# Kernel optimization log

Measured on AMD Instinct MI355X. Metric: run time of the kernel, lower is better.

The kernel has to match this reference:

```python
"""YOCO-style hybrid decoder trunk: gated DeltaNet layers, then differential-attention layers sharing one K/V.

Layers [0, DEPTH//2) use gated DeltaNet linear attention (chunked). Each has a combined q/k/v/z/beta/alpha
projection, a causal depthwise conv on q/k/v, L2-normalised q/k, per-head decay and a gated per-head RMSNorm.
The residual stream after the last DeltaNet layer (including its MLP) is projected once to a shared K/V.
Layers [DEPTH//2, DEPTH) use causal NoPE differential attention on that K/V, each with its own query
projection, lambda and sub-LN. Every layer ends with a squared-ReLU MLP. Each sub-layer is post-normalised:
x <- LayerNorm(alpha*x + f(x)).

Input x: (BATCH, SEQ, D_MODEL) float32. Output: (BATCH, SEQ, D_MODEL).
"""
import math
import jax, jax.numpy as jnp
from jax import lax

D_MODEL = 2048
BATCH = 8
SEQ = 4096
DEPTH = 4

N_A_LAYERS = DEPTH // 2
N_B_LAYERS = DEPTH - N_A_LAYERS
GDN_HEADS = 16
GDN_DK = 128
GDN_DV = 128
GDN_QK_WIDTH = GDN_HEADS * GDN_DK
GDN_V_WIDTH = GDN_HEADS * GDN_DV
GDN_CONV_CH = 2 * GDN_QK_WIDTH + GDN_V_WIDTH
GDN_PROJ = GDN_CONV_CH + GDN_V_WIDTH + 2 * GDN_HEADS
CONV_WIDTH = 4
CHUNK = 64
GDN_EPS = 1e-6
DIFF_HEADS = 16
DIFF_DK = D_MODEL // DIFF_HEADS // 2
DIFF_DV = 2 * DIFF_DK
DIFF_Q_WIDTH = 2 * DIFF_HEADS * DIFF_DK
DIFF_V_WIDTH = DIFF_HEADS * DIFF_DV
Q_BLOCK = 128
SUBLN_EPS = 1e-5
D_FF = 4 * D_MODEL
ALPHA = (2 * DEPTH) ** 0.25
BETA = (8 * DEPTH) ** -0.25
LN_EPS = 1e-5


def layer_norm(x, g, b):
    xf = x.astype(jnp.float32)
    mu = jnp.mean(xf, axis=-1, keepdims=True)
    var = jnp.mean(jnp.square(xf - mu), axis=-1, keepdims=True)
    return ((xf - mu) * lax.rsqrt(var + LN_EPS) * g + b).astype(x.dtype)


def rms_norm(x, w, eps):
    xf = x.astype(jnp.float32)
    return (xf * lax.rsqrt(jnp.mean(jnp.square(xf), axis=-1, keepdims=True) + eps) * w).astype(x.dtype)


def l2_normalize(x):
    xf = x.astype(jnp.float32)
    return xf * lax.rsqrt(jnp.sum(jnp.square(xf), axis=-1, keepdims=True) + GDN_EPS)


def causal_conv_silu(u, w):
    S = u.shape[1]
    K = w.shape[0]
    up = jnp.pad(u, ((0, 0), (K - 1, 0), (0, 0)))
    y = up[:, 0:S] * w[0]
    for j in range(1, K):
        y = y + up[:, j:j + S] * w[j]
    return jax.nn.silu(y)


def gated_delta_rule_chunked(q, k, v, g, beta):
    """q,k: [B,H,S,dk] (unit-norm k, scaled q); v: [B,H,S,dv]; g (log decay), beta: [B,H,S].
    Recurrence S_t = exp(g_t) S_{t-1} (I - beta_t k_t k_t^T) + beta_t k_t v_t^T, o_t = S_t^T q_t."""
    B, H, S, dk = q.shape
    dv = v.shape[-1]
    N = S // CHUNK
    q = q.reshape(B, H, N, CHUNK, dk)
    k = k.reshape(B, H, N, CHUNK, dk)
    v = v.reshape(B, H, N, CHUNK, dv)
    beta = beta.reshape(B, H, N, CHUNK)
    g = jnp.cumsum(g.reshape(B, H, N, CHUNK), axis=-1)
    causal = jnp.tril(jnp.ones((CHUNK, CHUNK), dtype=bool))
    strict = jnp.tril(jnp.ones((CHUNK, CHUNK), dtype=bool), k=-1)
    decay = jnp.exp(jnp.where(causal, g[..., :, None] - g[..., None, :], -jnp.inf))
    k_beta = k * beta[..., None]
    lower = jnp.where(strict, jnp.einsum('bhnid,bhnjd->bhnij', k_beta, k) * decay, 0.0)
    tri = lower + jnp.eye(CHUNK, dtype=lower.dtype)
    rhs = jnp.concatenate([v * beta[..., None], k_beta * jnp.exp(g)[..., None]], axis=-1)
    sol = lax.linalg.triangular_solve(tri, rhs, left_side=True, lower=True, unit_diagonal=True)
    u, w = sol[..., :dv], sol[..., dv:]
    attn_intra = jnp.einsum('bhnid,bhnjd->bhnij', q, k) * decay

    def step(state, inp):
        q_n, k_n, u_n, w_n, g_n, a_n = inp
        v_new = u_n - jnp.einsum('bhck,bhkv->bhcv', w_n, state)
        o = (jnp.einsum('bhck,bhkv->bhcv', q_n * jnp.exp(g_n)[..., None], state)
             + jnp.einsum('bhij,bhjv->bhiv', a_n, v_new))
        g_last = g_n[..., -1]
        state = (state * jnp.exp(g_last)[..., None, None]
                 + jnp.einsum('bhck,bhcv->bhkv', k_n * jnp.exp(g_last[..., None] - g_n)[..., None], v_new))
        return state, o

    to_front = lambda t: jnp.moveaxis(t, 2, 0)
    xs = (to_front(q), to_front(k), to_front(u), to_front(w), to_front(g), to_front(attn_intra))
    state0 = jnp.zeros((B, H, dk, dv), jnp.float32)
    _, o = lax.scan(step, state0, xs)
    return jnp.moveaxis(o, 0, 2).reshape(B, H, S, dv)


def gated_deltanet(x, w_in, conv_w, a_log, dt_bias, norm_w, w_out):
    B, S, _ = x.shape
    p = x @ w_in
    qkv = causal_conv_silu(p[..., :GDN_CONV_CH], conv_w)
    z = p[..., GDN_CONV_CH:GDN_CONV_CH + GDN_V_WIDTH]
    b = p[..., GDN_CONV_CH + GDN_V_WIDTH:GDN_CONV_CH + GDN_V_WIDTH + GDN_HEADS]
    a = p[..., GDN_CONV_CH + GDN_V_WIDTH + GDN_HEADS:]
    q = l2_normalize(qkv[..., :GDN_QK_WIDTH].reshape(B, S, GDN_HEADS, GDN_DK)) * (GDN_DK ** -0.5)
    k = l2_normalize(qkv[..., GDN_QK_WIDTH:2 * GDN_QK_WIDTH].reshape(B, S, GDN_HEADS, GDN_DK))
    v = qkv[..., 2 * GDN_QK_WIDTH:].reshape(B, S, GDN_HEADS, GDN_DV).astype(jnp.float32)
    beta = jax.nn.sigmoid(b.astype(jnp.float32))
    g = -jnp.exp(a_log.astype(jnp.float32)) * jax.nn.softplus(a.astype(jnp.float32) + dt_bias.astype(jnp.float32))
    tr = lambda t: jnp.swapaxes(t, 1, 2)
    o = gated_delta_rule_chunked(tr(q), tr(k), tr(v), tr(g), tr(beta))
    o = jnp.swapaxes(o, 1, 2).astype(x.dtype)
    o = rms_norm(o, norm_w, GDN_EPS) * jax.nn.silu(z.reshape(B, S, GDN_HEADS, GDN_DV))
    return o.reshape(B, S, GDN_V_WIDTH) @ w_out


def shared_kv(x, w_kv):
    B, S, _ = x.shape
    kv = x @ w_kv
    k = kv[..., :DIFF_Q_WIDTH].reshape(B, S, DIFF_HEADS, 2, DIFF_DK).transpose(0, 2, 3, 1, 4)
    v = kv[..., DIFF_Q_WIDTH:].reshape(B, S, DIFF_HEADS, DIFF_DV).transpose(0, 2, 1, 3)
    return k, v


def diff_attention(x, w_q, lam_params, subln_w, w_o, k_sh, v_sh, lambda_init):
    B, S, _ = x.shape
    nb = S // Q_BLOCK
    q = (x @ w_q).reshape(B, S, DIFF_HEADS, 2, DIFF_DK).transpose(0, 2, 3, 1, 4)
    qb = q.reshape(B, DIFF_HEADS, 2, nb, Q_BLOCK, DIFF_DK).transpose(3, 0, 1, 2, 4, 5)
    lp = lam_params.astype(jnp.float32)
    lam = jnp.exp(jnp.sum(lp[0] * lp[1])) - jnp.exp(jnp.sum(lp[2] * lp[3])) + lambda_init
    k_pos = jnp.arange(S)
    scale = DIFF_DK ** -0.5

    def block(args):
        q_i, i = args
        s = jnp.einsum('bhcqd,bhckd->bhcqk', q_i, k_sh).astype(jnp.float32) * scale
        q_pos = i * Q_BLOCK + jnp.arange(Q_BLOCK)
        s = jnp.where(k_pos[None, :] <= q_pos[:, None], s, -jnp.inf)
        p = jax.nn.softmax(s, axis=-1)
        attn = p[:, :, 0] - lam * p[:, :, 1]
        return jnp.einsum('bhqk,bhkv->bhqv', attn.astype(v_sh.dtype), v_sh)

    o = lax.map(block, (qb, jnp.arange(nb)))
    o = o.transpose(1, 2, 0, 3, 4).reshape(B, DIFF_HEADS, S, DIFF_DV)
    o = rms_norm(o, subln_w, SUBLN_EPS) * (1.0 - lambda_init)
    return o.transpose(0, 2, 1, 3).reshape(B, S, DIFF_V_WIDTH) @ w_o


def sq_relu_mlp(x, w_up, w_down):
    return jnp.square(jax.nn.relu(x @ w_up)) @ w_down


def setup_inputs(seed: int = 0) -> dict:
    key = jax.random.key(seed)
    ks = jax.random.split(key, 16)
    nrm = lambda k, shape, scale: jax.random.normal(k, shape, jnp.float32) * scale
    x = nrm(ks[0], (BATCH, SEQ, D_MODEL), 1.0)
    gdn_w_in = nrm(ks[1], (N_A_LAYERS, D_MODEL, GDN_PROJ), D_MODEL ** -0.5)
    gdn_conv_w = nrm(ks[2], (N_A_LAYERS, CONV_WIDTH, GDN_CONV_CH), CONV_WIDTH ** -0.5)
    gdn_a_log = jnp.log(jax.random.uniform(ks[3], (N_A_LAYERS, GDN_HEADS), jnp.float32, 1.0, 16.0))
    dt = jnp.exp(jax.random.uniform(ks[4], (N_A_LAYERS, GDN_HEADS), jnp.float32, math.log(1e-3), math.log(1e-1)))
    gdn_dt_bias = dt + jnp.log(-jnp.expm1(-dt))
    gdn_norm_w = 1.0 + nrm(ks[5], (N_A_LAYERS, GDN_DV), 0.02)
    gdn_w_out = nrm(ks[6], (N_A_LAYERS, GDN_V_WIDTH, D_MODEL), GDN_V_WIDTH ** -0.5 * BETA)
    diff_w_q = nrm(ks[7], (N_B_LAYERS, D_MODEL, DIFF_Q_WIDTH), D_MODEL ** -0.5)
    diff_lambda = nrm(ks[8], (N_B_LAYERS, 4, DIFF_DK), 0.1)
    diff_subln_w = 1.0 + nrm(ks[9], (N_B_LAYERS, DIFF_DV), 0.02)
    diff_w_o = nrm(ks[10], (N_B_LAYERS, DIFF_V_WIDTH, D_MODEL), DIFF_V_WIDTH ** -0.5 * BETA)
    shared_w_kv = nrm(ks[11], (D_MODEL, DIFF_Q_WIDTH + DIFF_V_WIDTH), D_MODEL ** -0.5)
    mlp_w_up = nrm(ks[12], (DEPTH, D_MODEL, D_FF), D_MODEL ** -0.5)
    mlp_w_down = nrm(ks[13], (DEPTH, D_FF, D_MODEL), D_FF ** -0.5 * BETA)
    ln_g = 1.0 + nrm(ks[14], (DEPTH, 2, D_MODEL), 0.02)
    ln_b = nrm(ks[15], (DEPTH, 2, D_MODEL), 0.02)
    return {"x": x, "gdn_w_in": gdn_w_in, "gdn_conv_w": gdn_conv_w, "gdn_a_log": gdn_a_log,
            "gdn_dt_bias": gdn_dt_bias, "gdn_norm_w": gdn_norm_w, "gdn_w_out": gdn_w_out,
            "diff_w_q": diff_w_q, "diff_lambda": diff_lambda, "diff_subln_w": diff_subln_w,
            "diff_w_o": diff_w_o, "shared_w_kv": shared_w_kv, "mlp_w_up": mlp_w_up,
            "mlp_w_down": mlp_w_down, "ln_g": ln_g, "ln_b": ln_b}


def reference(x, gdn_w_in, gdn_conv_w, gdn_a_log, gdn_dt_bias, gdn_norm_w, gdn_w_out,
              diff_w_q, diff_lambda, diff_subln_w, diff_w_o, shared_w_kv, mlp_w_up,
              mlp_w_down, ln_g, ln_b):
    k_sh = None
    v_sh = None
    for l in range(DEPTH):
        if l < N_A_LAYERS:
            h = gated_deltanet(x, gdn_w_in[l], gdn_conv_w[l], gdn_a_log[l], gdn_dt_bias[l],
                               gdn_norm_w[l], gdn_w_out[l])
        else:
            j = l - N_A_LAYERS
            lambda_init = 0.8 - 0.6 * math.exp(-0.3 * l)
            h = diff_attention(x, diff_w_q[j], diff_lambda[j], diff_subln_w[j], diff_w_o[j],
                               k_sh, v_sh, lambda_init)
        x = layer_norm(ALPHA * x + h, ln_g[l, 0], ln_b[l, 0])
        x = layer_norm(ALPHA * x + sq_relu_mlp(x, mlp_w_up[l], mlp_w_down[l]), ln_g[l, 1], ln_b[l, 1])
        if l == N_A_LAYERS - 1:
            k_sh, v_sh = shared_kv(x, shared_w_kv)
    return x
```

## Files before the change

kernel.hip:

```cpp
#include <hip/hip_runtime.h>
#include <hip/hip_bf16.h>
#include <cstdio>
#include <cstdint>
#include <cmath>

namespace pg8 {
#define PG8_LAS __attribute__((address_space(3)))
typedef unsigned short bf16_t;
typedef short bf16x8 __attribute__((ext_vector_type(8)));
typedef float f32x4 __attribute__((ext_vector_type(4)));
typedef unsigned u32x4 __attribute__((ext_vector_type(4)));
constexpr int BM = 256, BK = 64, HALF = 128, HTB = HALF * BK * 2  , STAGE_BYTES = 8 * HTB, NXCD = 8, WGM = 8;

__host__ __device__ __forceinline__ int lds_byte(int r, int c) { const int st = (r >> 4) * 2 + (c >> 5), rr = r & 15, cc = c & 31, ob = rr * 64 + cc * 2; return st * 1024 + (ob ^ (((ob >> 9) & 1) << 5)); }
__host__ __device__ __forceinline__ void stage_rc(int b, int& R, int& C) { const int st = b / 1024, sb = b % 1024, swz = sb ^ (((sb >> 9) & 1) << 5); R = (st >> 1) * 16 + swz / 64; C = (st & 1) * 32 + (swz % 64) / 2; }
__host__ __device__ __forceinline__ int perm32(int rho) { const int n = rho >> 4, i = rho & 15; return 8 * (i >> 2) + 4 * n + (i & 3); }

struct Unit { int pm, pn; };
struct Gemm { const bf16_t* A; const bf16_t* Bt; int M, N, K, lda; };

struct StaticOrder {
    int nM, nN, nwg, G, c;
    __host__ __device__ void init(int M, int N, int G_, int c_) { nM = M / BM; nN = N / BM; nwg = nM * nN; G = G_; c = c_; }
    __host__ __device__ bool next(int i, Unit& u) const {
        const long L = (long)i * G + c; if (L >= nwg) return false;
        int wgid = (int)L; { const int q = nwg / NXCD, r = nwg % NXCD, xcd = wgid % NXCD, off = wgid / NXCD; wgid = (xcd < r ? xcd * (q + 1) : r * (q + 1) + (xcd - r) * q) + off; }
        const int nig = WGM * nN, gid = wgid / nig, fm = gid * WGM, gsz = (nM - fm) < WGM ? (nM - fm) : WGM;
        u.pm = fm + ((wgid % nig) % gsz); u.pn = (wgid % nig) / gsz; return true;
    }
    __device__ __forceinline__ void a_ready(const Unit&) const {}
    __device__ __forceinline__ void done(const Unit&) const {}
};

__device__ __forceinline__ unsigned cvt_pk_bf16(float lo, float hi) { unsigned r; asm volatile("v_cvt_pk_bf16_f32 %0, %1, %2" : "=v"(r) : "v"(lo), "v"(hi)); return r; }

template <int ACT> struct EpiStore {
    static constexpr bool PERM = true, AFTER_DRAIN = false;
    bf16_t* O; int ldc; int split_cols; size_t split_stride; int scale_tile; float scale0; bf16_t* halo;
    __device__ __forceinline__ void operator()(const f32x4 (&acc)[2][2][4][2], const Unit& u, int wr, int wc, int fr, int fq) const {
        const int row0 = u.pm * BM + wr * 64 + fr; int colt = u.pn * BM; bf16_t* base = O;
        int t = 0; if (split_cols) { t = colt / split_cols; base += (size_t)t * split_stride; colt -= t * split_cols; }
        const float sc = (t == scale_tile) ? scale0 : 1.f;
        const int col0 = colt + wc * 32 + 8 * fq;
#pragma unroll
        for (int ai = 0; ai < 2; ++ai)
#pragma unroll
            for (int m = 0; m < 4; ++m) { const int row = row0 + ai * HALF + m * 16; bf16_t* rowp = base + (size_t)row * ldc + col0;
#pragma unroll
                for (int bj = 0; bj < 2; ++bj) { f32x4 v0 = acc[ai][bj][m][0], v1 = acc[ai][bj][m][1];
                    if (ACT == 1) {
#pragma unroll
                        for (int e = 0; e < 4; ++e) { const float a = fmaxf(v0[e], 0.f), b = fmaxf(v1[e], 0.f); v0[e] = a * a; v1[e] = b * b; } }
                    v0 = v0 * sc; v1 = v1 * sc; u32x4 w; w.x = cvt_pk_bf16(v0[0], v0[1]); w.y = cvt_pk_bf16(v0[2], v0[3]); w.z = cvt_pk_bf16(v1[0], v1[1]); w.w = cvt_pk_bf16(v1[2], v1[3]);
                    *(u32x4*)(rowp + bj * HALF) = w;
                    if (halo != nullptr && m == 3 && fr >= 13) { const int c = col0 + bj * HALF; if (c < 6144) *(u32x4*)(halo + ((size_t)(row >> 6) * 3 + (fr - 13)) * 6144 + c) = w; }
                } }
    }
};
struct EpiResid {
    static constexpr bool PERM = false, AFTER_DRAIN = false;
    const float* yin; float* yout; const float* mu; const float* rstd; const float* g; const float* b; int ldc; float alpha;
    __device__ __forceinline__ void operator()(const f32x4 (&acc)[2][2][4][2], const Unit& u, int wr, int wc, int fr, int fq) const {
        const int row0 = u.pm * BM + wr * 64 + fr; const int col0 = u.pn * BM + wc * 32 + 4 * fq;
        f32x4 gv[2][2], bv[2][2];
#pragma unroll
        for (int bj = 0; bj < 2; ++bj)
#pragma unroll
            for (int n = 0; n < 2; ++n) { gv[bj][n] = *(const f32x4*)(g + col0 + bj * HALF + n * 16); bv[bj][n] = *(const f32x4*)(b + col0 + bj * HALF + n * 16); }
#pragma unroll
        for (int ai = 0; ai < 2; ++ai)
#pragma unroll
            for (int m = 0; m < 4; ++m) { const int row = row0 + ai * HALF + m * 16; const float mr = mu[row], rs = rstd[row]; const size_t off = (size_t)row * ldc + col0;
#pragma unroll
                for (int bj = 0; bj < 2; ++bj)
#pragma unroll
                    for (int n = 0; n < 2; ++n) { const f32x4 yv = *(const f32x4*)(yin + off + bj * HALF + n * 16);
                        const f32x4 xv = ((yv - mr) * rs) * gv[bj][n] + bv[bj][n];
                        *(f32x4*)(yout + off + bj * HALF + n * 16) = xv * alpha + acc[ai][bj][m][n]; }
                if (m & 1) asm volatile("" ::: "memory"); }
    }
};

template <class Epi, class Sched, bool ALIGN_EPI = false, bool SP2 = false>
__device__ __forceinline__ void gemm_phase(PG8_LAS unsigned char* lds, const Gemm g, const Sched& S, const Epi& E) {
    int tid_ = threadIdx.x; asm volatile("" : "+v"(tid_));
    const int tid = tid_, wid = __builtin_amdgcn_readfirstlane(tid >> 6), lane = tid & 63, wr = wid >> 2, wc = wid & 3, fr = lane & 15, fq = lane >> 4;
    const int K = g.K, nt = K / BK, lda = g.lda;
    unsigned voffA[2], voffB[2];
#pragma unroll
    for (int i = 0; i < 2; ++i) { int R, C; stage_rc(tid * 16 + i * 8192, R, C); const int Rb = Epi::PERM ? ((R & ~31) + perm32(R & 31)) : R;
        voffA[i] = (unsigned)(R * lda + C) * 2u; voffB[i] = (unsigned)(Rb * K + C) * 2u; }
    const size_t kstep = (size_t)(BK * 2);
    const size_t hA = (size_t)HALF * lda * 2, hB = (size_t)HALF * K * 2;
    const size_t tA = 2 * hA, tB = 2 * hB;
    const unsigned ldsw = (unsigned)wid * 1024u;
    const int aoff = lds_byte(wr * 64 + fr, fq * 8), boff = lds_byte(wc * 32 + fr, fq * 8);
#define PG8_SA(b, h) (((b) * 2 + (h)) * HTB)
#define PG8_SB(b, h) ((4 + (b) * 2 + (h)) * HTB)
#define PG8_STAGE(bufoff, gbase, voff) do { _Pragma("unroll") for (int _i = 0; _i < 2; ++_i) \
        __builtin_amdgcn_global_load_lds((const unsigned*)((const char*)(gbase) + (voff)[_i]), (PG8_LAS unsigned*)(lds + (bufoff) + ldsw + _i * 8192), 16, 0, 0); } while (0)
#define PG8_LDA(dst, b, h) do { _Pragma("unroll") for (int m = 0; m < 4; ++m) _Pragma("unroll") for (int k = 0; k < 2; ++k) dst[m][k] = *(const PG8_LAS bf16x8*)(lds + PG8_SA(b, h) + aoff + m * 2048 + k * 1024); } while (0)
#define PG8_LDB(dst, b, h) do { _Pragma("unroll") for (int n = 0; n < 2; ++n) _Pragma("unroll") for (int k = 0; k < 2; ++k) dst[n][k] = *(const PG8_LAS bf16x8*)(lds + PG8_SB(b, h) + boff + n * 2048 + k * 1024); } while (0)
#define PG8_MMA(ai, bj, At, Bt) do { __builtin_amdgcn_s_setprio(1); _Pragma("unroll") for (int m = 0; m < 4; ++m) _Pragma("unroll") for (int n = 0; n < 2; ++n) _Pragma("unroll") for (int k = 0; k < 2; ++k) \
        acc[ai][bj][m][n] = __builtin_amdgcn_mfma_f32_16x16x32_bf16(Bt[n][k], At[m][k], acc[ai][bj][m][n], 0, 0, 0); __builtin_amdgcn_s_setprio(0); } while (0)
#define PG8_WAIT_V(n) asm volatile("s_waitcnt vmcnt(" #n ")" ::: "memory")
#define PG8_WAIT_L(n) asm volatile("s_waitcnt lgkmcnt(" #n ")" ::: "memory")
#define PG8_BAR __builtin_amdgcn_s_barrier()
#define PG8_SCHED __builtin_amdgcn_sched_barrier(0)
    Unit cur, nxt; int ui = 0;
    if (!S.next(0, cur)) return;
    f32x4 acc[2][2][4][2];
#pragma unroll
    for (int a = 0; a < 2; ++a)
#pragma unroll
        for (int b = 0; b < 2; ++b)
#pragma unroll
            for (int m = 0; m < 4; ++m)
#pragma unroll
                for (int n = 0; n < 2; ++n) acc[a][b][m][n] = (f32x4){0.f, 0.f, 0.f, 0.f};
    bf16x8 At[4][2], B0[2][2], B1[2][2];
    const char* cA = (const char*)g.A + (size_t)cur.pm * tA; const char* cB = (const char*)g.Bt + (size_t)cur.pn * tB;
    S.a_ready(cur);
    if constexpr (SP2) {
        PG8_STAGE(PG8_SB(0, 0), cB, voffB); PG8_STAGE(PG8_SB(0, 1), cB + hB, voffB); PG8_STAGE(PG8_SA(0, 0), cA, voffA); PG8_STAGE(PG8_SA(0, 1), cA + hA, voffA);
        if (wr == 1) PG8_BAR;
        PG8_WAIT_V(2); PG8_BAR;
        PG8_STAGE(PG8_SB(1, 0), cB + kstep, voffB); PG8_STAGE(PG8_SA(1, 0), cA + kstep, voffA); PG8_STAGE(PG8_SB(1, 1), cB + hB + kstep, voffB);
        PG8_WAIT_V(6); PG8_BAR;
    } else {
        PG8_STAGE(PG8_SB(0, 0), cB, voffB); PG8_STAGE(PG8_SA(0, 0), cA, voffA); PG8_STAGE(PG8_SB(0, 1), cB + hB, voffB); PG8_STAGE(PG8_SA(0, 1), cA + hA, voffA);
        if (wr == 1) PG8_BAR;
        PG8_WAIT_V(4); PG8_BAR;
        PG8_STAGE(PG8_SB(1, 0), cB + kstep, voffB); PG8_STAGE(PG8_SA(1, 0), cA + kstep, voffA); PG8_STAGE(PG8_SB(1, 1), cB + hB + kstep, voffB);
        PG8_WAIT_V(6); PG8_BAR;
    }
    for (;;) {
        const bool has_next = S.next(ui + 1, nxt);
        const char* nA = has_next ? (const char*)g.A + (size_t)nxt.pm * tA : cA; const char* nB = has_next ? (const char*)g.Bt + (size_t)nxt.pn * tB : cB;
        for (int t = 0; t < nt; t += 2) {
            const bool last = (t == nt - 2);
            const char* a1 = cA + (size_t)(t + 1) * kstep;
            const char* a2 = last ? nA : cA + (size_t)(t + 2) * kstep; const char* b2 = last ? nB : cB + (size_t)(t + 2) * kstep;
            const char* a3 = a2 + kstep; const char* b3 = b2 + kstep;
            if (last && has_next) S.a_ready(nxt);
            if constexpr (SP2) {
            PG8_LDB(B0, 0, 0); PG8_LDB(B1, 0, 1); PG8_SCHED; PG8_LDA(At, 0, 0); PG8_STAGE(PG8_SA(1, 1), a1 + hA, voffA);
            PG8_WAIT_V(8); PG8_WAIT_L(0); PG8_BAR; PG8_MMA(0, 0, At, B0); PG8_MMA(0, 1, At, B1); PG8_BAR; PG8_SCHED;
            PG8_LDA(At, 0, 1); PG8_STAGE(PG8_SB(0, 0), b2, voffB); PG8_STAGE(PG8_SB(0, 1), b2 + hB, voffB); PG8_STAGE(PG8_SA(0, 0), a2, voffA);
            PG8_WAIT_V(8); PG8_WAIT_L(0); PG8_BAR; PG8_MMA(1, 0, At, B0); PG8_MMA(1, 1, At, B1); PG8_BAR; PG8_SCHED;
            PG8_LDB(B0, 1, 0); PG8_LDB(B1, 1, 1); PG8_SCHED; PG8_LDA(At, 1, 0); PG8_STAGE(PG8_SA(0, 1), a2 + hA, voffA);
            PG8_WAIT_V(8); PG8_WAIT_L(0); PG8_BAR; PG8_MMA(0, 0, At, B0); PG8_MMA(0, 1, At, B1); PG8_BAR; PG8_SCHED;
            PG8_LDA(At, 1, 1); PG8_STAGE(PG8_SB(1, 0), b3, voffB); PG8_STAGE(PG8_SB(1, 1), b3 + hB, voffB); PG8_STAGE(PG8_SA(1, 0), a3, voffA);
            PG8_WAIT_V(8); PG8_WAIT_L(0); PG8_BAR; PG8_MMA(1, 0, At, B0); PG8_MMA(1, 1, At, B1); PG8_BAR; PG8_SCHED;
            } else {
            PG8_LDB(B0, 0, 0); PG8_SCHED; PG8_LDA(At, 0, 0); PG8_STAGE(PG8_SA(1, 1), a1 + hA, voffA);
            PG8_WAIT_L(8); PG8_BAR; PG8_WAIT_L(0); PG8_MMA(0, 0, At, B0); PG8_BAR; PG8_SCHED;
            PG8_LDB(B1, 0, 1); PG8_STAGE(PG8_SB(0, 0), b2, voffB);
            PG8_BAR; PG8_WAIT_L(0); PG8_MMA(0, 1, At, B1); PG8_BAR;
            PG8_LDA(At, 0, 1); PG8_STAGE(PG8_SA(0, 0), a2, voffA);
            PG8_BAR; PG8_WAIT_L(0); PG8_MMA(1, 0, At, B0); PG8_BAR; PG8_SCHED;
            PG8_STAGE(PG8_SB(0, 1), b2 + hB, voffB);
            PG8_WAIT_V(6); PG8_BAR; PG8_MMA(1, 1, At, B1); PG8_BAR;
            PG8_LDB(B0, 1, 0); PG8_SCHED; PG8_LDA(At, 1, 0); PG8_STAGE(PG8_SA(0, 1), a2 + hA, voffA);
            PG8_WAIT_L(8); PG8_BAR; PG8_WAIT_L(0); PG8_MMA(0, 0, At, B0); PG8_BAR; PG8_SCHED;
            PG8_LDB(B1, 1, 1); PG8_STAGE(PG8_SB(1, 0), b3, voffB);
            PG8_BAR; PG8_WAIT_L(0); PG8_MMA(0, 1, At, B1); PG8_BAR;
            PG8_LDA(At, 1, 1); PG8_STAGE(PG8_SA(1, 0), a3, voffA);
            PG8_BAR; PG8_WAIT_L(0); PG8_MMA(1, 0, At, B0); PG8_BAR; PG8_SCHED;
            PG8_STAGE(PG8_SB(1, 1), b3 + hB, voffB);
            PG8_WAIT_V(6); PG8_BAR; PG8_MMA(1, 1, At, B1); PG8_BAR;
            }
        }
        if constexpr (ALIGN_EPI) { if (wr == 0) PG8_BAR; }
        if constexpr (!Epi::AFTER_DRAIN) { E(acc, cur, wr, wc, fr, fq); S.done(cur); }
        if (!has_next) break;
#pragma unroll
        for (int a = 0; a < 2; ++a)
#pragma unroll
            for (int b = 0; b < 2; ++b)
#pragma unroll
                for (int m = 0; m < 4; ++m)
#pragma unroll
                    for (int n = 0; n < 2; ++n) acc[a][b][m][n] = (f32x4){0.f, 0.f, 0.f, 0.f};
        cur = nxt; cA = nA; cB = nB; ++ui;
        if constexpr (ALIGN_EPI) { if (wr == 1) PG8_BAR; }
    }
    PG8_WAIT_V(0);
    if constexpr (!ALIGN_EPI) { if (wr == 0) PG8_BAR; }
    PG8_BAR;
#undef PG8_SA
#undef PG8_SB
#undef PG8_STAGE
#undef PG8_LDA
#undef PG8_LDB
#undef PG8_MMA
#undef PG8_WAIT_V
#undef PG8_WAIT_L
#undef PG8_BAR
#undef PG8_SCHED
}
}
#include <hip/hip_bf16.h>
namespace attn_body {
using bf16=__hip_bfloat16;
using bf16x8=__attribute__((ext_vector_type(8)))short;
using s16x4=__attribute__((ext_vector_type(4)))short;
using f32x16=__attribute__((ext_vector_type(16)))float;
using u32x4=__attribute__((ext_vector_type(4)))unsigned;
constexpr int BATCH=8,SEQ=4096,D=64,DM=2048;
constexpr int NW=8,QBLK=32,QB=QBLK*NW,KVBLK=64,NQB=SEQ/QB;
constexpr int ATTN_PITCH=DM, ATTN_UNIT_ROWS=QB;
__device__ __forceinline__ int crow(int r,int hi){return (r&3)+8*(r>>2)+4*hi;}
#define SBAR() __builtin_amdgcn_sched_barrier(0)
__device__ __forceinline__ void cmask(f32x16&p0,f32x16&p1,int jb,int qrel,int hi){
  const float NEG=-INFINITY; int kb=64*jb+4*hi;
  #pragma unroll
  for(int r=0;r<16;++r){int kv=kb+(r&3)+8*(r>>2); if(kv>qrel)p0[r]=NEG; if(kv+32>qrel)p1[r]=NEG;}
}

constexpr int NSLOT=3, SLOTB=8192;
constexpr int LDS_K=0, LDS_V=NSLOT*SLOTB, LDS_WS=2*NSLOT*SLOTB, LDS_OST=LDS_WS+NW*64*4, LDS_BYTES=LDS_OST+NW*4096;
constexpr float C2=0.125f*1.4426950408889634f;
__device__ __forceinline__ void glds16(const void*gsrc,unsigned lds_dst){unsigned keep;
  asm volatile("s_mov_b32 %0, m0\n\ts_mov_b32 m0, %2\n\ts_nop 0\n\tglobal_load_lds_dwordx4 %1, off\n\ts_mov_b32 m0, %0":"=&s"(keep):"v"(gsrc),"s"(lds_dst):"memory");}
__device__ __forceinline__ float max3f(float a,float b,float c){float r;asm("v_max3_f32 %0, %1, %2, %3":"=v"(r):"v"(a),"v"(b),"v"(c));return r;}
__device__ __forceinline__ float max2f(float a,float b){float r;asm("v_max_f32_e32 %0, %1, %2":"=v"(r):"v"(a),"v"(b));return r;}
__device__ __forceinline__ float fadd_s(float a,float b){float r;asm("v_add_f32_e32 %0, %1, %2":"=v"(r):"v"(a),"v"(b));return r;}
__device__ __forceinline__ float fsub_s(float a,float b){float r;asm("v_sub_f32_e32 %0, %1, %2":"=v"(r):"v"(a),"v"(b));return r;}
typedef float f32x2_t __attribute__((ext_vector_type(2))); typedef __bf16 bf16x2_t __attribute__((ext_vector_type(2)));
__device__ __forceinline__ unsigned cvtpk_s(float lo,float hi){f32x2_t v={lo,hi};bf16x2_t b=__builtin_convertvector(v,bf16x2_t);return __builtin_bit_cast(unsigned,b);}
#define WAIT_BAR(N) asm volatile("s_waitcnt vmcnt(" #N ") lgkmcnt(0)\n\ts_barrier":::"memory")

__device__ __forceinline__ void qkt(f32x16&p0,f32x16&p1,const char*Kslot,const bf16x8*qr,const f32x16&negm,int r32,int hi){
  const char*kb=Kslot+hi*1024+r32*16;
  #pragma unroll
  for(int d0=0;d0<4;++d0){
    const bf16x8 b0=*reinterpret_cast<const bf16x8*>(kb+d0*2048);
    const bf16x8 b1=*reinterpret_cast<const bf16x8*>(kb+d0*2048+512);
    if(d0==0){p0=__builtin_amdgcn_mfma_f32_32x32x16_bf16(b0,qr[0],negm,0,0,0);p1=__builtin_amdgcn_mfma_f32_32x32x16_bf16(b1,qr[0],negm,0,0,0);}
    else{p0=__builtin_amdgcn_mfma_f32_32x32x16_bf16(b0,qr[d0],p0,0,0,0);p1=__builtin_amdgcn_mfma_f32_32x32x16_bf16(b1,qr[d0],p1,0,0,0);}}
}
typedef __attribute__((address_space(3))) const char* lds_cptr;
typedef short v4i16_t __attribute__((ext_vector_type(4)));
__device__ __forceinline__ void kload8(bf16x8*kf,lds_cptr kp){
  kf[0]=*(const __attribute__((address_space(3))) bf16x8*)(kp);      kf[1]=*(const __attribute__((address_space(3))) bf16x8*)(kp+512);
  kf[2]=*(const __attribute__((address_space(3))) bf16x8*)(kp+2048); kf[3]=*(const __attribute__((address_space(3))) bf16x8*)(kp+2560);
  kf[4]=*(const __attribute__((address_space(3))) bf16x8*)(kp+4096); kf[5]=*(const __attribute__((address_space(3))) bf16x8*)(kp+4608);
  kf[6]=*(const __attribute__((address_space(3))) bf16x8*)(kp+6144); kf[7]=*(const __attribute__((address_space(3))) bf16x8*)(kp+6656);
}
__device__ __forceinline__ void kload2(bf16x8*kf,lds_cptr kp,int j){ kf[2*j]=*(const __attribute__((address_space(3))) bf16x8*)(kp+j*2048); kf[2*j+1]=*(const __attribute__((address_space(3))) bf16x8*)(kp+j*2048+512); }
__device__ __forceinline__ s16x4 vtr(lds_cptr p){ return __builtin_bit_cast(s16x4,__builtin_amdgcn_ds_read_tr16_b64_v4i16((__attribute__((address_space(3))) v4i16_t*)p)); }
__device__ __forceinline__ float rowmax(const f32x16&p0,const f32x16&p1){
  float a=max3f(p0[0],p0[1],p1[0]),b=max3f(p0[2],p0[3],p1[1]);a=max3f(a,p1[2],p1[3]);
  #pragma unroll
  for(int r=4;r<16;r+=4){a=max3f(a,p0[r],p0[r+1]);b=max3f(b,p0[r+2],p0[r+3]);a=max3f(a,p1[r],p1[r+1]);b=max3f(b,p1[r+2],p1[r+3]);}
  const float m=max2f(a,b);
  auto rr=__builtin_amdgcn_permlane32_swap(__float_as_uint(m),__float_as_uint(m),false,false);
  return max2f(__uint_as_float(rr[0]),__uint_as_float(rr[1]));
}
__device__ __forceinline__ void pv(f32x16*o,int vb,bf16x8 pa0,bf16x8 pa1,bf16x8 pa2,bf16x8 pa3){
  #pragma unroll
  for(int d0=0;d0<2;++d0){s16x4 lo[4],hi[4];
    #pragma unroll
    for(int ks=0;ks<4;++ks){
      asm volatile("ds_read_b64_tr_b16 %0,%1 offset:%c2":"=&v"(lo[ks]):"v"(vb),"i"(d0*4096+ks*1024):"memory");
      asm volatile("ds_read_b64_tr_b16 %0,%1 offset:%c2":"=&v"(hi[ks]):"v"(vb),"i"(d0*4096+ks*1024+512):"memory");}
    asm volatile("s_waitcnt lgkmcnt(0)":::"memory");SBAR();
    #define PK(k) (bf16x8){lo[k][0],lo[k][1],lo[k][2],lo[k][3],hi[k][0],hi[k][1],hi[k][2],hi[k][3]}
    o[d0]=__builtin_amdgcn_mfma_f32_32x32x16_bf16(pa0,PK(0),o[d0],0,0,0);
    o[d0]=__builtin_amdgcn_mfma_f32_32x32x16_bf16(pa1,PK(1),o[d0],0,0,0);
    o[d0]=__builtin_amdgcn_mfma_f32_32x32x16_bf16(pa2,PK(2),o[d0],0,0,0);
    o[d0]=__builtin_amdgcn_mfma_f32_32x32x16_bf16(pa3,PK(3),o[d0],0,0,0);
    #undef PK
  }
}

#ifndef ATTN_STORE16
#define ATTN_STORE16(p,v) (*(u32x4*)(p)=(v))
#endif
template<int THRL> __device__ __forceinline__ void attn_unit(int b,int qkcol,int vcol,int ocol,int qb,const bf16*Q,const bf16*__restrict__ K,const bf16*__restrict__ V,bf16*O,char*shm){
  int tid_=threadIdx.x; asm volatile("":"+v"(tid_));
  const int tid=tid_,lane=tid&63,r32=lane&31,hi=lane>>5; const int wid=__builtin_amdgcn_readfirstlane(tid>>6);
  const long rowbase=(long)b*SEQ; const int q0=qb*QB;
  const bf16*Qw=Q+(rowbase+q0+wid*QBLK)*DM+qkcol;
  const bf16*Kh=K+rowbase*DM+qkcol,*Vh=V+rowbase*DM+vcol;
  const unsigned lds0=(unsigned)(uintptr_t)shm;
  float*wsf=(float*)(shm+LDS_WS)+wid*64;
  const bf16*ksrc=Kh+(long)lane*DM+wid*8;
  const bf16*vsrc=Vh+(long)(16*(wid&3)+(lane>>2))*DM+(wid>>2)*32+(lane&3)*8;
  const unsigned kdst=lds0+LDS_K+wid*1024, vdst=lds0+LDS_V+wid*1024;
  #define DMA_K(t,slot) glds16(ksrc+(long)(t)*KVBLK*DM,(unsigned)__builtin_amdgcn_readfirstlane(kdst+(slot)))
  #define DMA_V(t,slot) glds16(vsrc+(long)(t)*KVBLK*DM,(unsigned)__builtin_amdgcn_readfirstlane(vdst+(slot)))
  const int vb0=(int)(lds0+LDS_V)+((lane>>4)&1)*32+(lane&3)*8+(4*hi+((lane&15)>>2))*64;
  const char*Kbase=shm+LDS_K; bf16x8 kf[8];
  const lds_cptr shm3=(lds_cptr)shm; const lds_cptr kp0=shm3+LDS_K+hi*1024+r32*16; const lds_cptr vp0=shm3+LDS_V+((lane>>4)&1)*32+(lane&3)*8+(4*hi+((lane&15)>>2))*64;
  const int NT=(q0+QB)/KVBLK;
  DMA_K(0,0);DMA_V(0,0);DMA_K(1,SLOTB);
  bf16x8 qr[4];
  #pragma unroll
  for(int d0=0;d0<4;++d0)qr[d0]=*reinterpret_cast<const bf16x8*>(&Qw[(long)r32*DM+d0*16+hi*8]);
  float mhat=0.f,l_reg=0.f;f32x16 o[2];o[0]=f32x16{};o[1]=f32x16{};f32x16 negm=f32x16{};asm volatile("":"+v"(negm));
  const int qrel=wid*QBLK+r32;
  #define CMASK(P0,P1,t) do{int jb_=(t)-(NT-4); if(jb_>=0)cmask(P0,P1,jb_,qrel,hi);}while(0)
  bool resc=false;
  #define START(P0,P1) do{ const float rm=rowmax(P0,P1); resc=false; \
    { const float dl=rm; mhat=fadd_s(mhat,dl); \
      _Pragma("unroll") for(int r=0;r<16;++r){P0[r]=fsub_s(P0[r],dl);P1[r]=fsub_s(P1[r],dl);} \
      _Pragma("unroll") for(int r=0;r<16;++r)negm[r]=-mhat; asm volatile("":"+v"(negm)); } \
    _Pragma("unroll") for(int r=0;r<16;++r)P0[r]=__builtin_amdgcn_exp2f(P0[r]); }while(0)
  #define RESC() do{ if(resc){ asm volatile("s_waitcnt lgkmcnt(0)":::"memory"); \
      _Pragma("unroll") for(int d_=0;d_<2;++d_) _Pragma("unroll") for(int r=0;r<16;++r)o[d_][r]*=wsf[crow(r,hi)]; } }while(0)
  f32x16 pA0,pA1,pB0,pB1;
  int sl_prev=0,sl_cur=0,sl_next=SLOTB;
  #define ROT() do{sl_prev=sl_cur;sl_cur=sl_next;sl_next=(sl_next==(NSLOT-1)*SLOTB)?0:sl_next+SLOTB;}while(0)
  DMA_K(2,2*SLOTB);
  WAIT_BAR(3);
  qkt(pA0,pA1,Kbase,qr,negm,r32,hi);asm volatile("s_nop 15\n\ts_nop 7":"+v"(pA0),"+v"(pA1));CMASK(pA0,pA1,0);
  START(pA0,pA1);
  _Pragma("unroll") for(int r=0;r<16;++r)pA1[r]=__builtin_amdgcn_exp2f(pA1[r]);
  WAIT_BAR(0);
  DMA_K(3,0);DMA_V(1,SLOTB);
  ROT();
  kload8(kf,kp0+sl_cur);
  WAIT_BAR(2);
  s16x4 vlo[8],vhi[8]; u32x4 pw0,pw1,pw2,pw3;
  #define PKW(P,B) cvtpk_s(P[B],P[B+1])
  #define PAF(k) __builtin_bit_cast(bf16x8,pw##k)
  #define VFR(i) (bf16x8){vlo[i][0],vlo[i][1],vlo[i][2],vlo[i][3],vhi[i][0],vhi[i][1],vhi[i][2],vhi[i][3]}
  #define PIN(x) asm volatile("":"+v"(x))
  #define MX3(a,b,c) __builtin_fmaxf(__builtin_fmaxf((a),(b)),(c))
  #define GAPA(MF,A0,A1,A2,A3,W0,W1,PW) do{ MF; sacc+=A0; sacc+=A1; sacc+=A2; sacc+=A3; PIN(sacc); W0; W1; PIN(PW); SBAR(); }while(0)
  #define EX(v) __builtin_amdgcn_exp2f(v)
  #define GAPB(MF,X,B) do{ MF; X[B]=EX(X[B]); X[B+1]=EX(X[B+1]); X[B+2]=EX(X[B+2]); X[B+3]=EX(X[B+3]); PIN(X); SBAR(); }while(0)
  #define VRD(i) do{ vlo[i]=vtr(vp_+(((i)>>2)*4096+((i)&3)*1024)); vhi[i]=vtr(vp_+(((i)>>2)*4096+((i)&3)*1024+512)); }while(0)
  #define KRD(G,j) do{ if(G){ kload2(kf,kp0+sl_next,j); SBAR(); } }while(0)
  #define STEP(C0,C1,P0,P1,t,GK,GV,GL) do{ SBAR(); \
    const lds_cptr vp_=vp0+sl_prev; \
    VRD(0); SBAR(); float sacc=(P0[0]+P0[1]); \
    GAPA(C0=__builtin_amdgcn_mfma_f32_32x32x16_bf16(kf[0],qr[0],negm,0,0,0), P0[2],P0[3],P0[4],P0[5],     pw0[0]=PKW(P0,0), pw0[1]=PKW(P0,2), pw0); \
    VRD(4); SBAR(); GAPA(C1=__builtin_amdgcn_mfma_f32_32x32x16_bf16(kf[1],qr[0],negm,0,0,0), P0[6],P0[7],P0[8],P0[9],     pw0[2]=PKW(P0,4), pw0[3]=PKW(P0,6), pw0); \
    VRD(1); SBAR(); GAPA(C0=__builtin_amdgcn_mfma_f32_32x32x16_bf16(kf[2],qr[1],C0,0,0,0),   P0[10],P0[11],P0[12],P0[13], pw1[0]=PKW(P0,8), pw1[1]=PKW(P0,10), pw1); \
    VRD(5); SBAR(); GAPA(C1=__builtin_amdgcn_mfma_f32_32x32x16_bf16(kf[3],qr[1],C1,0,0,0),   P0[14],P0[15],P1[0],P1[1],   pw1[2]=PKW(P0,12),pw1[3]=PKW(P0,14), pw1); \
    VRD(2); SBAR(); GAPA(C0=__builtin_amdgcn_mfma_f32_32x32x16_bf16(kf[4],qr[2],C0,0,0,0),   P1[2],P1[3],P1[4],P1[5],     pw2[0]=PKW(P1,0), pw2[1]=PKW(P1,2), pw2); \
    VRD(6); SBAR(); GAPA(C1=__builtin_amdgcn_mfma_f32_32x32x16_bf16(kf[5],qr[2],C1,0,0,0),   P1[6],P1[7],P1[8],P1[9],     pw2[2]=PKW(P1,4), pw2[3]=PKW(P1,6), pw2); \
    VRD(3); SBAR(); GAPA(C0=__builtin_amdgcn_mfma_f32_32x32x16_bf16(kf[6],qr[3],C0,0,0,0),   P1[10],P1[11],P1[12],P1[13], pw3[0]=PKW(P1,8), pw3[1]=PKW(P1,10), pw3); \
    VRD(7); SBAR(); GAPA(C1=__builtin_amdgcn_mfma_f32_32x32x16_bf16(kf[7],qr[3],C1,0,0,0),   P1[14],P1[15],0.f,0.f,       pw3[2]=PKW(P1,12),pw3[3]=PKW(P1,14), pw3); \
    l_reg+=sacc; \
    if(GK){DMA_K((t)+3,sl_cur);} if(GV){DMA_V((t)+1,sl_next);} \
    CMASK(C0,C1,t); \
    { float a=MX3(C0[0],C0[1],C1[0]),b=MX3(C0[2],C0[3],C1[1]); a=MX3(a,C1[2],C1[3]); \
      _Pragma("unroll") for(int r=4;r<16;r+=4){a=MX3(a,C0[r],C0[r+1]);b=MX3(b,C0[r+2],C0[r+3]);a=MX3(a,C1[r],C1[r+1]);b=MX3(b,C1[r+2],C1[r+3]);} \
      float rm=__builtin_fmaxf(a,b); { auto rr=__builtin_amdgcn_permlane32_swap(__float_as_uint(rm),__float_as_uint(rm),false,false); rm=__builtin_fmaxf(__uint_as_float(rr[0]),__uint_as_float(rr[1])); } \
      resc=false; \
      if(__builtin_expect(__any(rm>(float)THRL),0)){ const float dl=__builtin_fmaxf(rm,0.f); mhat+=dl; \
        _Pragma("unroll") for(int r=0;r<16;++r){C0[r]-=dl;C1[r]-=dl;} \
        _Pragma("unroll") for(int r=0;r<16;++r)negm[r]=-mhat; asm volatile("":"+v"(negm)); \
        const float f=__builtin_amdgcn_exp2f(-dl); l_reg*=f; if(hi==0)wsf[r32]=f; resc=true; } } \
    SBAR(); \
    GAPB(o[0]=__builtin_amdgcn_mfma_f32_32x32x16_bf16(PAF(0),VFR(0),o[0],0,0,0), C0,0); \
    GAPB(o[1]=__builtin_amdgcn_mfma_f32_32x32x16_bf16(PAF(0),VFR(4),o[1],0,0,0), C0,4); \
    KRD(GL,0); GAPB(o[0]=__builtin_amdgcn_mfma_f32_32x32x16_bf16(PAF(1),VFR(1),o[0],0,0,0), C0,8); \
    KRD(GL,1); GAPB(o[1]=__builtin_amdgcn_mfma_f32_32x32x16_bf16(PAF(1),VFR(5),o[1],0,0,0), C0,12); \
    KRD(GL,2); GAPB(o[0]=__builtin_amdgcn_mfma_f32_32x32x16_bf16(PAF(2),VFR(2),o[0],0,0,0), C1,0); \
    KRD(GL,3); GAPB(o[1]=__builtin_amdgcn_mfma_f32_32x32x16_bf16(PAF(2),VFR(6),o[1],0,0,0), C1,4); \
    GAPB(o[0]=__builtin_amdgcn_mfma_f32_32x32x16_bf16(PAF(3),VFR(3),o[0],0,0,0), C1,8); \
    GAPB(o[1]=__builtin_amdgcn_mfma_f32_32x32x16_bf16(PAF(3),VFR(7),o[1],0,0,0), C1,12); \
    }while(0)
  int t=1;
  #undef CMASK
  #define CMASK(P0,P1,t) do{}while(0)
  for(;t+5<NT;t+=2){
    STEP(pB0,pB1,pA0,pA1,t,true,true,true);     WAIT_BAR(2); RESC(); ROT();
    STEP(pA0,pA1,pB0,pB1,t+1,true,true,true);   WAIT_BAR(2); RESC(); ROT();
  }
  #undef CMASK
  #define CMASK(P0,P1,t) do{int jb_=(t)-(NT-4); if(jb_>=0)cmask(P0,P1,jb_,qrel,hi);}while(0)
  #define ENDW(tt) do{ if((tt)+3<NT){WAIT_BAR(2);} else if((tt)+2<NT){WAIT_BAR(1);} else {WAIT_BAR(0);} }while(0)
  for(;t+1<NT;t+=2){
    STEP(pB0,pB1,pA0,pA1,t,(t+3<NT),(t+1<NT),(t+1<NT));       ENDW(t);   RESC(); ROT();
    STEP(pA0,pA1,pB0,pB1,t+1,(t+4<NT),(t+2<NT),(t+2<NT));     ENDW(t+1); RESC(); ROT();
  }
  STEP(pB0,pB1,pA0,pA1,NT-1,false,false,false); RESC();
  { float sacc=pB0[0]+pB0[1]; _Pragma("unroll") for(int r=2;r<16;++r)sacc+=pB0[r]; _Pragma("unroll") for(int r=0;r<16;++r)sacc+=pB1[r]; l_reg+=sacc;
    pw0=(u32x4){PKW(pB0,0),PKW(pB0,2),PKW(pB0,4),PKW(pB0,6)};pw1=(u32x4){PKW(pB0,8),PKW(pB0,10),PKW(pB0,12),PKW(pB0,14)};pw2=(u32x4){PKW(pB1,0),PKW(pB1,2),PKW(pB1,4),PKW(pB1,6)};pw3=(u32x4){PKW(pB1,8),PKW(pB1,10),PKW(pB1,12),PKW(pB1,14)};
    SBAR(); pv(o,vb0+sl_cur,PAF(0),PAF(1),PAF(2),PAF(3)); }
  #undef PKW
  #undef PAF
  #undef VFR
  #undef PIN
  #undef MX3
  #undef GAPA
  #undef GAPB
  #undef EX
  #undef VRD
  #undef KRD
  #undef STEP
  #undef ENDW
  {auto rr=__builtin_amdgcn_permlane32_swap(__float_as_uint(l_reg),__float_as_uint(l_reg),false,false);l_reg=__uint_as_float(rr[0])+__uint_as_float(rr[1]);}
  if(hi==0)wsf[32+r32]=l_reg;asm volatile("s_waitcnt lgkmcnt(0)":::"memory");
  float rli[16];
  #pragma unroll
  for(int r=0;r<16;++r)rli[r]=__builtin_amdgcn_rcpf(wsf[32+crow(r,hi)]);
  bf16*Ow=O+(rowbase+q0+wid*QBLK)*DM+ocol;
  { bf16*stg=(bf16*)(shm+LDS_OST)+wid*2048;
    #pragma unroll
    for(int r=0;r<16;++r){const int orow=crow(r,hi);
      #pragma unroll
      for(int d0=0;d0<2;++d0)stg[orow*64+d0*32+r32]=__float2bfloat16(o[d0][r]*rli[r]);}
    asm volatile("s_waitcnt lgkmcnt(0)":::"memory");
    #pragma unroll
    for(int i=0;i<4;++i){const int row=i*8+(lane>>3),ch=lane&7; const u32x4 v=*(const u32x4*)(stg+row*64+ch*8); ATTN_STORE16(Ow+(long)row*DM+ch*8,v);} }
  asm volatile("s_waitcnt lgkmcnt(0)\n\ts_barrier":::"memory");
  #undef DMA_K
  #undef DMA_V
  #undef CMASK
  #undef START
  #undef RESC
  #undef ROT
}
constexpr int ATTN_LDS_BYTES=LDS_BYTES;
struct AttnTensors { const bf16* Q; const bf16* K; const bf16* V; bf16* O0; bf16* O1; };
struct AttnUnit { int b, h, c, e, qb; };
struct StaticOrder {
  int vcu, G;
  __device__ __forceinline__ explicit StaticOrder(int grid,int block):vcu((grid%8==0)?(block%8)*(grid/8)+block/8:block),G(grid){}
  __device__ __forceinline__ bool next(int i,AttnUnit&u)const{ const int per=32; const int trip=vcu+(i/per)*G; if(trip>=BATCH*16*2)return false; const int j=i%per;
    u.b=trip>>5; u.h=(trip>>1)&15; u.c=trip&1; u.e=j>>4; u.qb=15-(j&15); return true; }
  __device__ __forceinline__ void a_ready(const AttnUnit&)const{}
  __device__ __forceinline__ void done(const AttnUnit&)const{}
};
template<class Sched,int THRL=8> __device__ __forceinline__ void attn_phase(char*lds,const AttnTensors&T,const Sched&S){
  AttnUnit u;
  for(int i=0;S.next(i,u);++i){ S.a_ready(u); attn_unit<THRL>(u.b,u.h*128+u.c*64,u.h*128+u.e*64,u.h*128+u.e*64,u.qb,T.Q,T.K,T.V,u.c?T.O1:T.O0,lds); S.done(u); }
}
#undef SBAR
#undef WAIT_BAR
}

constexpr int NWAVES = 8;
#ifndef MK_PER_PHASE
#define MK_PER_PHASE 0
#endif

constexpr int BATCH = 8, SEQ = 4096, DMODEL = 2048, MROWS = BATCH * SEQ, DFF = 8192, NHEADS = 16, HD = 128;
constexpr int GDN_PROJ = 8224, GDN_MAIN = 8192, CONVC = 6144, NCG = MROWS / 64;
constexpr float ALPHA_RES = 1.6817928305074292f;
constexpr float LN_EPS = 1e-5f, GDN_EPS = 1e-6f, SUBLN_EPS = 1e-5f;
constexpr int N_PHASES = 39;

constexpr size_t MiB = 1u << 20;
constexpr size_t WS_CTL = 0, CTL_ZERO_BYTES = 1 * MiB;
constexpr size_t WS_ONES = 1 * MiB, WS_ZEROS = WS_ONES + 8192, WS_MU = WS_ONES + 65536, WS_RSTD = WS_MU + 131072;
constexpr size_t WS_BETA = 2 * MiB, WS_G = 4 * MiB;
constexpr size_t WS_HALO = 9 * MiB;
constexpr size_t WS_WA = 27 * MiB, WS_WB = 60 * MiB;
constexpr size_t WS_ATTN = 27 * MiB;
constexpr size_t WS_XB = 92 * MiB;
constexpr size_t WS_Y = 220 * MiB;
constexpr size_t WS_R1 = 476 * MiB;
constexpr size_t WS_END = 988 * MiB;
constexpr size_t QTR = 128 * MiB;
constexpr int CW_TMO = 0;
constexpr int CW_BAR = 4096;

constexpr int RING_OFF = 0, RING_BYTES = 131072;
constexpr int LDSCTL_OFF = RING_BYTES, MISC_OFF = LDSCTL_OFF + 320;
constexpr int LDS_BYTES = 147456;
static_assert(MISC_OFF + 128 <= LDS_BYTES, "LDS map");

#define GAS __attribute__((address_space(1)))
#define LAS __attribute__((address_space(3)))
typedef unsigned short bf16;
typedef unsigned v4u __attribute__((ext_vector_type(4)));
typedef unsigned v2u __attribute__((ext_vector_type(2)));
typedef float f32x4 __attribute__((ext_vector_type(4)));
typedef float f32x16 __attribute__((ext_vector_type(16)));
typedef short bf16x8 __attribute__((ext_vector_type(8)));
typedef GAS unsigned gu32;
typedef GAS unsigned long long gu64;
#define RLX_AGENT __ATOMIC_RELAXED, __HIP_MEMORY_SCOPE_AGENT
#define LDS_WAIT() asm volatile("s_waitcnt lgkmcnt(0)" ::: "memory")
#define VM_WAIT() asm volatile("s_waitcnt vmcnt(0)" ::: "memory")
#define WG_BAR() asm volatile("s_waitcnt lgkmcnt(0)\n\ts_barrier" ::: "memory")
__device__ __forceinline__ unsigned f2bf(float f) { unsigned u = __builtin_bit_cast(unsigned, f); return (u + 0x7fffu + ((u >> 16) & 1u)) >> 16; }
__device__ __forceinline__ unsigned pk2(float lo, float hi) { return f2bf(lo) | (f2bf(hi) << 16); }
__device__ __forceinline__ float bflo(unsigned w) { return __builtin_bit_cast(float, w << 16); }
__device__ __forceinline__ float bfhi(unsigned w) { return __builtin_bit_cast(float, w & 0xffff0000u); }
__device__ __forceinline__ float bf2f(bf16 h) { return __builtin_bit_cast(float, (unsigned)h << 16); }
__device__ __forceinline__ float fast_exp(float x) { return __builtin_amdgcn_exp2f(x * 1.4426950408889634f); }
__device__ __forceinline__ float silu_f(float x) { return x * __builtin_amdgcn_rcpf(1.f + __expf(-x)); }

#define XB_TMO      128
#define XB_XCNT(j)  (256  + 64 * (j))
#define XB_XSUB(j)  (1280 + 64 * (j))
#define XB_XGEN(j)  (2304 + 64 * (j))
#define XB_TOP      3328
#define XB_TOPGEN   3392
#define XCD_BAR_WORDS 3456
#define XB_SPIN_CAP (1u << 18)

__device__ __forceinline__ unsigned xb_ld(unsigned* p)              { return __hip_atomic_load(p, __ATOMIC_RELAXED, __HIP_MEMORY_SCOPE_AGENT); }
__device__ __forceinline__ unsigned xb_add(unsigned* p, unsigned v) { return __hip_atomic_fetch_add(p, v, __ATOMIC_RELAXED, __HIP_MEMORY_SCOPE_AGENT); }
__device__ __forceinline__ unsigned xb_xcc_id() { return (unsigned)__builtin_amdgcn_s_getreg((3 << 11) | 20) & 0xFu; }
#define XB_SPIN(cond, bar) do { unsigned _sp = 0; while (cond) { __builtin_amdgcn_s_sleep(1); \
    if ((++_sp & 255u) == 0u) { if (xb_ld(&(bar)[XB_TMO])) break; if (_sp > XB_SPIN_CAP) { atomicAdd(&(bar)[XB_TMO], 1u); break; } } } } while (0)

struct XcdBarrier {
    unsigned* bar; unsigned x;
    volatile LAS unsigned* st;
};
__device__ __forceinline__ XcdBarrier xcd_barrier_post(unsigned* bar, volatile LAS unsigned* st) {
    XcdBarrier b; b.bar = bar; b.x = xb_xcc_id(); b.st = st;
    if (threadIdx.x == 0) (void)xb_add(&bar[XB_XCNT(b.x)], 1u);
    return b;
}
__device__ __forceinline__ void xcd_barrier_complete(unsigned* bar, unsigned x, unsigned& nloc, unsigned& nx) {
    const unsigned G = gridDim.x * gridDim.y * gridDim.z;
    unsigned sum, cnt, mine, sp = 0u;
    for (;;) {
        sum = 0u; cnt = 0u; mine = 0u;
#pragma unroll
        for (unsigned j = 0; j < 16; ++j) { const unsigned c = xb_ld(&bar[XB_XCNT(j)]); sum += c; cnt += (c > 0u) ? 1u : 0u; mine = (j == x) ? c : mine; }
        if (sum == G) break;
        __builtin_amdgcn_s_sleep(1);
        if ((++sp & 255u) == 0u) { if (xb_ld(&bar[XB_TMO])) break; if (sp > XB_SPIN_CAP) { atomicAdd(&bar[XB_TMO], 1u); break; } }
    }
    nloc = mine > 0u ? mine : 1u; nx = cnt > 0u ? cnt : 1u;
}
__device__ __forceinline__ void xcd_barrier(const XcdBarrier& b) {
    asm volatile("s_waitcnt vmcnt(0)" ::: "memory");
    __syncthreads();
    if (threadIdx.x == 0) {
        unsigned* bar = b.bar;
        __builtin_amdgcn_s_waitcnt(0);
        unsigned nloc = b.st[0], nx = b.st[1];
        if (nloc == 0u) { xcd_barrier_complete(bar, b.x, nloc, nx); b.st[0] = nloc; b.st[1] = nx; }
        const unsigned old = xb_add(&bar[XB_XSUB(b.x)], 1u);
        const unsigned gen = old / nloc;
        if (old + 1u == (gen + 1u) * nloc) {
            __builtin_amdgcn_fence(__ATOMIC_RELEASE, "agent");
            asm volatile("s_waitcnt vmcnt(0)" ::: "memory");
            const unsigned og = xb_add(&bar[XB_TOP], 1u);
            const unsigned tg = og / nx;
            if (og + 1u == (tg + 1u) * nx) xb_add(&bar[XB_TOPGEN], 1u);
            else XB_SPIN(xb_ld(&bar[XB_TOPGEN]) == tg, bar);
            __builtin_amdgcn_fence(__ATOMIC_ACQUIRE, "agent");
            xb_add(&bar[XB_XGEN(b.x)], 1u);
            asm volatile("s_waitcnt vmcnt(0)" ::: "memory");
        } else {
            XB_SPIN(xb_ld(&bar[XB_XGEN(b.x)]) == gen, bar);
            __builtin_amdgcn_fence(__ATOMIC_ACQUIRE, "agent");
            asm volatile("s_waitcnt vmcnt(0)" ::: "memory");
        }
    }
    __syncthreads();
}

__device__ __forceinline__ float wave_sum(float v) {
#pragma unroll
    for (int o = 1; o < 64; o <<= 1) v += __shfl_xor(v, o);
    return v;
}
__device__ __forceinline__ float sum16(float v) {
    v += __shfl_xor(v, 1); v += __shfl_xor(v, 2); v += __shfl_xor(v, 4); v += __shfl_xor(v, 8); return v;
}
__device__ __forceinline__ void transpose_item(const float* W, int K, int ldw, int n_begin, int nblk, bf16* WT, int row_off, LAS float* scr, int item, int lane) {
    const int kb = item / nblk, nb = item % nblk, k0 = 64 * kb, n0 = 32 * nb;
#pragma unroll 8
    for (int i = 0; i < 32; ++i) { const int kk = 2 * i + (lane >> 5); scr[kk * 33 + (lane & 31)] = W[(size_t)(k0 + kk) * ldw + n_begin + n0 + (lane & 31)]; }
    LDS_WAIT(); asm volatile("" ::: "memory");
    const int c = lane & 7;
#pragma unroll
    for (int j = 0; j < 4; ++j) { const int n = (lane >> 3) + 8 * j; const LAS float* s = scr + (8 * c) * 33 + n;
        v4u o; o.x = pk2(s[0 * 33], s[1 * 33]); o.y = pk2(s[2 * 33], s[3 * 33]); o.z = pk2(s[4 * 33], s[5 * 33]); o.w = pk2(s[6 * 33], s[7 * 33]);
        *(GAS v4u*)(WT + (size_t)(row_off + n0 + n) * K + k0 + 8 * c) = o; }
    LDS_WAIT(); asm volatile("" ::: "memory");
}
__device__ __forceinline__ void convert_w(LAS unsigned char* lds, int gw, int NGW, int wave, int lane, const float* W, int K, int ldw, int n_begin, int ncols, bf16* WT, int row_off) {
    LAS float* scr = (LAS float*)(lds + RING_OFF + wave * 16384);
    const int nblk = ncols / 32, nitems = (K / 64) * nblk;
    for (int it = gw; it < nitems; it += NGW) transpose_item(W, K, ldw, n_begin, nblk, WT, row_off, scr, it, lane);
}
__device__ __forceinline__ void row_to_bf16(const float* xrow, bf16* orow, int lane) {
    const GAS f32x4* xr = (const GAS f32x4*)xrow + lane; GAS v2u* o8 = (GAS v2u*)orow + lane;
#pragma unroll
    for (int j = 0; j < 8; ++j) { const f32x4 v = xr[64 * j]; v2u w; w.x = pk2(v.x, v.y); w.y = pk2(v.z, v.w); o8[64 * j] = w; }
}
__device__ __forceinline__ void ln_row(const float* yrow, const float* g, const float* b, float* mu, float* rstd, bf16* xbrow, float* outrow, int lane) {
    const GAS f32x4* yr = (const GAS f32x4*)yrow + lane;
    f32x4 v[8]; float s = 0.f;
#pragma unroll
    for (int j = 0; j < 8; ++j) { v[j] = yr[64 * j]; s += (v[j].x + v[j].y) + (v[j].z + v[j].w); }
    const float mean = wave_sum(s) * (1.f / DMODEL); float s2 = 0.f;
#pragma unroll
    for (int j = 0; j < 8; ++j) { v[j] = v[j] - mean; s2 += (v[j].x * v[j].x + v[j].y * v[j].y) + (v[j].z * v[j].z + v[j].w * v[j].w); }
    const float rs = 1.f / sqrtf(wave_sum(s2) * (1.f / DMODEL) + LN_EPS);
    if (lane == 0) { *mu = mean; *rstd = rs; }
    const GAS f32x4* gr = (const GAS f32x4*)g + lane; const GAS f32x4* br = (const GAS f32x4*)b + lane;
#pragma unroll
    for (int j = 0; j < 8; ++j) { const f32x4 o = (v[j] * rs) * gr[64 * j] + br[64 * j];
        if (xbrow) { v2u w; w.x = pk2(o.x, o.y); w.y = pk2(o.z, o.w); ((GAS v2u*)xbrow + lane)[64 * j] = w; }
        if (outrow) ((GAS f32x4*)outrow + lane)[64 * j] = o; }
}
#define MFMA32(a, b, c) __builtin_amdgcn_mfma_f32_32x32x16_bf16((a), (b), (c), 0, 0, 0)

__device__ __forceinline__ void ba_proj(const bf16* xb, const bf16* wt  , const float* a_log, const float* dt_bias, float* beta, float* g, int gw, int NGW, int lane) {
    const int r32 = lane & 31, hi = lane >> 5;
    for (int wu = gw; wu < MROWS / 32; wu += NGW) {
        const bf16* ap = xb + (size_t)(wu * 32 + r32) * DMODEL + 8 * hi; const bf16* bp = wt + (size_t)(GDN_MAIN + r32) * DMODEL + 8 * hi;
        f32x16 acc = {};
#pragma unroll 1
        for (int s0 = 0; s0 < DMODEL / 16; s0 += 8) {
            bf16x8 a[8], b[8];
#pragma unroll
            for (int s = 0; s < 8; ++s) { a[s] = *(const bf16x8*)(ap + (s0 + s) * 16); b[s] = *(const bf16x8*)(bp + (s0 + s) * 16); }
#pragma unroll
            for (int s = 0; s < 8; ++s) acc = MFMA32(a[s], b[s], acc);
        }
        const int j = r32 & 15; const float al = -__expf(a_log[j]), db = dt_bias[j];
#pragma unroll
        for (int r = 0; r < 16; ++r) { const int t = wu * 32 + (r & 3) + 8 * (r >> 2) + 4 * hi; const float v = acc[r];
            if (r32 < 16) beta[(size_t)t * 16 + j] = __builtin_amdgcn_rcpf(1.f + __expf(-v));
            else { const float z = v + db; const float sp = z > 20.f ? z : log1pf(__expf(z)); g[(size_t)t * 16 + j] = al * sp; } }
    }
}

constexpr int G2_TS = 136;
constexpr int G2_AS = 68, G2_A = 0, G2_GC = G2_A + 64 * G2_AS * 4, G2_BT = G2_GC + 256, G2_Q = G2_BT + 256, G2_K = G2_Q + 64 * G2_TS * 2, G2_V = G2_K + 64 * G2_TS * 2, G2_END = G2_V + 64 * G2_TS * 2;
static_assert(G2_END <= RING_BYTES, "G2 LDS");
__device__ __forceinline__ void gdn_chunk_phase(LAS unsigned char* lds, bf16* p, const bf16* halo, const float* beta, float* g, bf16* wbuf, bf16* attn, const float* conv_w, int vcu, int G) {
    int tid_ = threadIdx.x; asm volatile("" : "+v"(tid_));
    const int tid = tid_, lane = tid & 63, wid = __builtin_amdgcn_readfirstlane(tid >> 6), r32 = lane & 31, hi = lane >> 5;
    LAS bf16* Qs = (LAS bf16*)(lds + G2_Q); LAS bf16* Ks = (LAS bf16*)(lds + G2_K); LAS bf16* Vs = (LAS bf16*)(lds + G2_V);
    LAS float* As = (LAS float*)(lds + G2_A); LAS float* gcs = (LAS float*)(lds + G2_GC); LAS float* bts = (LAS float*)(lds + G2_BT);
    asm volatile("" : "+v"(Qs), "+v"(Ks), "+v"(Vs), "+v"(As), "+v"(gcs), "+v"(bts));
    for (int u = vcu; u < NCG * NHEADS; u += G) {
        const int cg = u >> 4, h = u & 15, n = cg & 63; const size_t row0 = (size_t)cg * 64;
        {
            const int cgp = lane & 15, sub = lane >> 4, tA = 8 * wid + 2 * sub;
#pragma unroll
            for (int X = 0; X < 3; ++X) {
                const int col = X * 2048 + h * HD + 8 * cgp;
                float raw[5][8];
#pragma unroll
                for (int rr = 0; rr < 5; ++rr) { const int rel = tA - 3 + rr; v4u v = {0u, 0u, 0u, 0u};
                    if (rel >= 0) v = *(const v4u*)(p + (row0 + rel) * GDN_MAIN + col);
                    else if (n > 0) v = *(const v4u*)(halo + ((size_t)(cg - 1) * 3 + (rel + 3)) * CONVC + col);
                    raw[rr][0] = bflo(v.x); raw[rr][1] = bfhi(v.x); raw[rr][2] = bflo(v.y); raw[rr][3] = bfhi(v.y); raw[rr][4] = bflo(v.z); raw[rr][5] = bfhi(v.z); raw[rr][6] = bflo(v.w); raw[rr][7] = bfhi(v.w); }
                float o0[8], o1[8];
#pragma unroll
                for (int c = 0; c < 8; ++c) { o0[c] = 0.f; o1[c] = 0.f; }
#pragma unroll
                for (int j = 0; j < 4; ++j) { const f32x4 wa = *(const f32x4*)(conv_w + (size_t)j * CONVC + col), wb = *(const f32x4*)(conv_w + (size_t)j * CONVC + col + 4);
#pragma unroll
                    for (int c = 0; c < 8; ++c) { const float w = c < 4 ? wa[c] : wb[c - 4]; o0[c] += w * raw[j][c]; o1[c] += w * raw[j + 1][c]; } }
                float s0 = 0.f, s1 = 0.f;
#pragma unroll
                for (int c = 0; c < 8; ++c) { o0[c] = silu_f(o0[c]); o1[c] = silu_f(o1[c]); s0 += o0[c] * o0[c]; s1 += o1[c] * o1[c]; }
                if (X < 2) { s0 = sum16(s0); s1 = sum16(s1); const float sc = X == 0 ? 0.08838834764831845f : 1.f; const float f0 = sc * __builtin_amdgcn_rsqf(s0 + GDN_EPS), f1 = sc * __builtin_amdgcn_rsqf(s1 + GDN_EPS);
#pragma unroll
                    for (int c = 0; c < 8; ++c) { o0[c] *= f0; o1[c] *= f1; } }
                LAS bf16* T = X == 0 ? Qs : (X == 1 ? Ks : Vs);
                v4u w0, w1; w0.x = pk2(o0[0], o0[1]); w0.y = pk2(o0[2], o0[3]); w0.z = pk2(o0[4], o0[5]); w0.w = pk2(o0[6], o0[7]);
                w1.x = pk2(o1[0], o1[1]); w1.y = pk2(o1[2], o1[3]); w1.z = pk2(o1[4], o1[5]); w1.w = pk2(o1[6], o1[7]);
                *(LAS v4u*)(T + tA * G2_TS + 8 * cgp) = w0; *(LAS v4u*)(T + (tA + 1) * G2_TS + 8 * cgp) = w1;
            }
            if (wid == 0) {
                float gv = g[(row0 + lane) * 16 + h];
#pragma unroll
                for (int o = 1; o < 64; o <<= 1) { const float t = __shfl_up(gv, o); if (lane >= o) gv += t; }
                gcs[lane] = gv; bts[lane] = beta[(row0 + lane) * 16 + h]; g[(row0 + lane) * 16 + h] = gv;
            }
        }
        __syncthreads();
        {
            const int rb = (wid >> 1) & 1, cb = wid & 1; const bool isA = wid < 4;
            f32x16 acc = {};
            if (!(rb == 0 && cb == 1)) {
                const LAS bf16* Ar = (isA ? Ks : Qs) + (32 * rb + r32) * G2_TS + 8 * hi; const LAS bf16* Br = Ks + (32 * cb + r32) * G2_TS + 8 * hi;
#pragma unroll
                for (int s = 0; s < 8; ++s) acc = MFMA32(*(const LAS bf16x8*)(Ar + 16 * s), *(const LAS bf16x8*)(Br + 16 * s), acc);
            }
            const int j = 32 * cb + r32; const float gj = gcs[j];
            bf16* at = attn + (size_t)u * 4096;
#pragma unroll
            for (int r = 0; r < 16; ++r) { const int i = 32 * rb + (r & 3) + 8 * (r >> 2) + 4 * hi; const float gi = gcs[i];
                if (isA) { const float d = (i > j) ? __expf(gi - gj) : 0.f; As[i * G2_AS + j] = (i > j) ? bts[i] * acc[r] * d : 0.f; }
                else { const float d = (i >= j) ? __expf(gi - gj) : 0.f; at[i * 64 + j] = (bf16)f2bf((i >= j) ? acc[r] * d : 0.f); } }
        }
        __syncthreads();
        if (wid < 4) {
            const int c = tid; float x[64]; const bool isK = c >= 128;
            const LAS bf16* src = isK ? Ks + (c - 128) : Vs + c;
#pragma unroll
            for (int i = 0; i < 64; ++i) { x[i] = bts[i] * bf2f(src[i * G2_TS]); if ((i & 7) == 7) asm volatile("" ::: "memory"); }
            if (isK) {
#pragma unroll
                for (int i = 0; i < 64; ++i) { x[i] *= __expf(gcs[i]); if ((i & 7) == 7) asm volatile("" ::: "memory"); }
            }
#pragma unroll
            for (int i = 1; i < 64; ++i) {
                float xi = x[i];
#pragma unroll
                for (int j4 = 0; j4 < (i + 3) / 4; ++j4) { const f32x4 a = *(const LAS f32x4*)(As + i * G2_AS + 4 * j4);
#pragma unroll
                    for (int k = 0; k < 4; ++k) if (4 * j4 + k < i) xi -= a[k] * x[4 * j4 + k]; }
                x[i] = xi;
                asm volatile("" ::: "memory");
            }
            if (c < 128) {
                bf16* dst = p + (row0 + (c & 63)) * GDN_MAIN + 4096 + h * HD + (c >> 6) * 64;
#pragma unroll
                for (int q = 0; q < 8; ++q) { v4u w; w.x = pk2(x[8 * q], x[8 * q + 1]); w.y = pk2(x[8 * q + 2], x[8 * q + 3]); w.z = pk2(x[8 * q + 4], x[8 * q + 5]); w.w = pk2(x[8 * q + 6], x[8 * q + 7]); *(v4u*)(dst + 8 * q) = w; }
            } else {
                bf16* dst = wbuf + row0 * DMODEL + h * HD + (c - 128);
#pragma unroll
                for (int i = 0; i < 64; ++i) dst[(size_t)i * DMODEL] = (bf16)f2bf(x[i]);
            }
        } else {
            const int tt = tid - 256;
            {
                const int cgp = tt & 15, r0 = tt >> 4;
#pragma unroll
                for (int r = 0; r < 4; ++r) { const int i = r0 + 16 * r; const float e = __expf(gcs[i]); const v4u v = *(const LAS v4u*)(Qs + i * G2_TS + 8 * cgp); v4u w;
                    w.x = pk2(bflo(v.x) * e, bfhi(v.x) * e); w.y = pk2(bflo(v.y) * e, bfhi(v.y) * e); w.z = pk2(bflo(v.z) * e, bfhi(v.z) * e); w.w = pk2(bflo(v.w) * e, bfhi(v.w) * e);
                    *(v4u*)(p + (row0 + i) * GDN_MAIN + h * HD + 8 * cgp) = w; }
            }
            {
                const int dk = tt & 127, th = tt >> 7; const float gl = gcs[63];
                bf16* dst = p + (row0 + (dk >> 1)) * GDN_MAIN + 2048 + h * HD + (dk & 1) * 64 + 32 * th;
#pragma unroll
                for (int q = 0; q < 4; ++q) { float v[8];
#pragma unroll
                    for (int k = 0; k < 8; ++k) { const int tk = 32 * th + 8 * q + k; v[k] = bf2f(Ks[tk * G2_TS + dk]) * __expf(gl - gcs[tk]); }
                    v4u w; w.x = pk2(v[0], v[1]); w.y = pk2(v[2], v[3]); w.z = pk2(v[4], v[5]); w.w = pk2(v[6], v[7]); *(v4u*)(dst + 8 * q) = w; }
            }
        }
        __syncthreads();
    }
}

constexpr int G3_STS = 136, G3_VTS = 72;
constexpr int G3_ST = 0, G3_VT = 64 * G3_STS * 2, G3_END = G3_VT + 64 * G3_VTS * 2;
__device__ __forceinline__ void gdn_scan_phase(LAS unsigned char* lds, bf16* p, const bf16* wbuf, const bf16* attn, const float* g, int vcu, int G) {
    int tid_ = threadIdx.x; asm volatile("" : "+v"(tid_));
    const int tid = tid_, lane = tid & 63, wid = __builtin_amdgcn_readfirstlane(tid >> 6), r32 = lane & 31, hi = lane >> 5;
    const int role = wid >> 2, a = (wid >> 1) & 1, bb = wid & 1, r = wid >> 1;
    LAS bf16* ST = (LAS bf16*)(lds + G3_ST); LAS bf16* VT = (LAS bf16*)(lds + G3_VT);
    for (int unit = vcu; unit < BATCH * NHEADS * 2; unit += G) {
        const int bh = unit >> 1, e = unit & 1, b = bh >> 4, h = bh & 15;
        for (int i = tid; i < G3_VT / 4; i += NWAVES * 64) ((LAS unsigned*)lds)[i] = 0u;
        f32x16 Sacc = {};
        __syncthreads();
        const bf16* aBase = role == 0 ? wbuf + (size_t)(32 * a + r32) * DMODEL + h * HD + 8 * hi : p + (size_t)(32 * a + r32) * GDN_MAIN + h * HD + 8 * hi;
        const size_t aPitch = role == 0 ? DMODEL : GDN_MAIN;
        const int dkr = 32 * r + r32;
        const bf16* kBase = p + (size_t)(dkr >> 1) * GDN_MAIN + 2048 + h * HD + (dkr & 1) * 64 + 8 * hi;
        const bf16* uBase = p + (size_t)(32 * bb + r32) * GDN_MAIN + 4096 + h * HD + e * 64 + 32 * a + 4 * hi;
        const bf16* pBase = attn + (size_t)(32 * a + r32) * 64 + 8 * hi;
        bf16* oBase = p + 4096 + h * HD + e * 64 + 32 * bb + r32;
        const LAS bf16* sRd = ST + (32 * bb + r32) * G3_STS + 8 * hi; const LAS bf16* vRd = VT + (32 * bb + r32) * G3_VTS + 8 * hi;
        LAS bf16* vWr = VT + (32 * bb + r32) * G3_VTS + 32 * a + 4 * hi; LAS bf16* sWr = ST + (32 * bb + r32) * G3_STS + 32 * r + 4 * hi;
#define G3_LOAD_A(nn) do { const size_t row0_ = (size_t)b * SEQ + (size_t)(nn) * 64; \
            _Pragma("unroll") for (int s = 0; s < 8; ++s) Af[s] = *(const bf16x8*)(aBase + row0_ * aPitch + 16 * s); } while (0)
#define G3_LOAD_U(nn) do { const size_t row0_ = (size_t)b * SEQ + (size_t)(nn) * 64; \
            _Pragma("unroll") for (int q = 0; q < 4; ++q) Uf[q] = *(const v2u*)(uBase + row0_ * GDN_MAIN + 8 * q); } while (0)
#define G3_LOAD_PK(nn) do { const size_t row0_ = (size_t)b * SEQ + (size_t)(nn) * 64; \
            if (role == 1) { const bf16* pp_ = pBase + ((size_t)(b * 64 + (nn)) * 16 + h) * 4096; _Pragma("unroll") for (int s = 0; s < 4; ++s) Pf[s] = *(const bf16x8*)(pp_ + 16 * s); } \
            _Pragma("unroll") for (int s = 0; s < 4; ++s) Kf[s] = *(const bf16x8*)(kBase + row0_ * GDN_MAIN + 16 * s); \
            dd = __expf(g[(row0_ + 63) * 16 + h]); } while (0)
        bf16x8 Af[8], Kf[4], Pf[4]; v2u Uf[4]; float dd;
#pragma unroll
        for (int s = 0; s < 4; ++s) { Pf[s] = (bf16x8){0, 0, 0, 0, 0, 0, 0, 0}; Uf[s] = (v2u){0u, 0u}; }
        G3_LOAD_A(0); if (role == 0) G3_LOAD_U(0); G3_LOAD_PK(0);
#pragma unroll 1
        for (int n = 0; n < 64; ++n) {
            const size_t row0_ = (size_t)b * SEQ + (size_t)n * 64; const int nn = (n + 1 < 64) ? n + 1 : n;
            f32x16 acc_ = {};
#pragma unroll
            for (int s = 0; s < 8; ++s) acc_ = MFMA32(Af[s], *(const LAS bf16x8*)(sRd + 16 * s), acc_);
            G3_LOAD_A(nn);
            if (role == 0) {
#pragma unroll
                for (int q = 0; q < 4; ++q) { v2u w_;
                    w_.x = pk2(bflo(Uf[q].x) - acc_[4 * q], bfhi(Uf[q].x) - acc_[4 * q + 1]); w_.y = pk2(bflo(Uf[q].y) - acc_[4 * q + 2], bfhi(Uf[q].y) - acc_[4 * q + 3]);
                    *(LAS v2u*)(vWr + 8 * q) = w_; }
                G3_LOAD_U(nn);
            }
            WG_BAR();
            bf16x8 Vf_[4];
#pragma unroll
            for (int s = 0; s < 4; ++s) Vf_[s] = *(const LAS bf16x8*)(vRd + 16 * s);
            if (role == 1) {
#pragma unroll
                for (int s = 0; s < 4; ++s) acc_ = MFMA32(Pf[s], Vf_[s], acc_);
#pragma unroll
                for (int rr = 0; rr < 16; ++rr) oBase[(row0_ + 32 * a + (rr & 3) + 8 * (rr >> 2) + 4 * hi) * GDN_MAIN] = (bf16)f2bf(acc_[rr]);
            }
            Sacc = Sacc * dd;
#pragma unroll
            for (int s = 0; s < 4; ++s) Sacc = MFMA32(Kf[s], Vf_[s], Sacc);
            G3_LOAD_PK(nn);
#pragma unroll
            for (int q = 0; q < 4; ++q) { v2u w_; w_.x = pk2(Sacc[4 * q], Sacc[4 * q + 1]); w_.y = pk2(Sacc[4 * q + 2], Sacc[4 * q + 3]); *(LAS v2u*)(sWr + 8 * q) = w_; }
            WG_BAR();
        }
#undef G3_LOAD_A
#undef G3_LOAD_U
#undef G3_LOAD_PK
        VM_WAIT(); __syncthreads();
    }
}

__device__ __forceinline__ void gdn_gate_phase(bf16* p, const float* norm_w, int gw, int NGW, int lane) {
    for (int m = gw; m < MROWS; m += NGW) {
        bf16* orow = p + (size_t)m * GDN_MAIN + 4096; const bf16* zrow = p + (size_t)m * GDN_MAIN + 6144;
#pragma unroll
        for (int it = 0; it < 4; ++it) { const int col = it * 512 + lane * 8;
            const v4u ov = *(const v4u*)(orow + col), zv = *(const v4u*)(zrow + col);
            float o[8] = {bflo(ov.x), bfhi(ov.x), bflo(ov.y), bfhi(ov.y), bflo(ov.z), bfhi(ov.z), bflo(ov.w), bfhi(ov.w)};
            float z[8] = {bflo(zv.x), bfhi(zv.x), bflo(zv.y), bfhi(zv.y), bflo(zv.z), bfhi(zv.z), bflo(zv.w), bfhi(zv.w)};
            float s = 0.f;
#pragma unroll
            for (int c = 0; c < 8; ++c) s += o[c] * o[c];
            s = sum16(s); const float rs = __builtin_amdgcn_rsqf(s * (1.f / HD) + GDN_EPS);
            const f32x4 wa = *(const f32x4*)(norm_w + (col & 127)), wb = *(const f32x4*)(norm_w + (col & 127) + 4);
#pragma unroll
            for (int c = 0; c < 8; ++c) o[c] = o[c] * rs * (c < 4 ? wa[c] : wb[c - 4]) * silu_f(z[c]);
            v4u w; w.x = pk2(o[0], o[1]); w.y = pk2(o[2], o[3]); w.z = pk2(o[4], o[5]); w.w = pk2(o[6], o[7]); *(v4u*)(orow + col) = w; }
    }
}

__device__ __forceinline__ void diff_combine_phase(const bf16* o0, const bf16* o1, bf16* og, const float* lam_params  , const float* subln_w, float lambda_init, int gw, int NGW, int lane) {
    const float e1 = wave_sum(lam_params[lane] * lam_params[64 + lane]), e2 = wave_sum(lam_params[128 + lane] * lam_params[192 + lane]);
    const float lam = __expf(e1) - __expf(e2) + lambda_init, post = 1.f - lambda_init;
    for (int m = gw; m < MROWS; m += NGW) {
#pragma unroll
        for (int it = 0; it < 4; ++it) { const int col = it * 512 + lane * 8; const size_t off = (size_t)m * DMODEL + col;
            const v4u av = *(const v4u*)(o0 + off), bv = *(const v4u*)(o1 + off);
            float d[8] = {bflo(av.x) - lam * bflo(bv.x), bfhi(av.x) - lam * bfhi(bv.x), bflo(av.y) - lam * bflo(bv.y), bfhi(av.y) - lam * bfhi(bv.y),
                          bflo(av.z) - lam * bflo(bv.z), bfhi(av.z) - lam * bfhi(bv.z), bflo(av.w) - lam * bflo(bv.w), bfhi(av.w) - lam * bfhi(bv.w)};
            float s = 0.f;
#pragma unroll
            for (int c = 0; c < 8; ++c) s += d[c] * d[c];
            s = sum16(s); const float rs = post * __builtin_amdgcn_rsqf(s * (1.f / HD) + SUBLN_EPS);
            const f32x4 wa = *(const f32x4*)(subln_w + (col & 127)), wb = *(const f32x4*)(subln_w + (col & 127) + 4);
#pragma unroll
            for (int c = 0; c < 8; ++c) d[c] = d[c] * rs * (c < 4 ? wa[c] : wb[c - 4]);
            v4u w; w.x = pk2(d[0], d[1]); w.y = pk2(d[2], d[3]); w.z = pk2(d[4], d[5]); w.w = pk2(d[6], d[7]); *(v4u*)(og + off) = w; }
    }
}
#ifndef PG8_SP2
#define PG8_SP2 true
#endif
#ifndef PG8_ALIGN
#define PG8_ALIGN true
#endif
#ifndef EN_P0
#define EN_P0 1
#endif
#ifndef EN_G1
#define EN_G1 1
#endif
#ifndef EN_G2
#define EN_G2 1
#endif
#ifndef EN_G3
#define EN_G3 1
#endif
#ifndef EN_G4
#define EN_G4 1
#endif
#ifndef EN_G5
#define EN_G5 1
#endif
#ifndef EN_G6
#define EN_G6 1
#endif
#ifndef EN_G7
#define EN_G7 1
#endif
#ifndef EN_G8
#define EN_G8 1
#endif
#ifndef EN_G9
#define EN_G9 1
#endif
#ifndef EN_D1
#define EN_D1 1
#endif
#ifndef EN_D2
#define EN_D2 1
#endif
#ifndef EN_D3
#define EN_D3 1
#endif
#ifndef EN_D4
#define EN_D4 1
#endif
#ifndef EN_D5
#define EN_D5 1
#endif
#ifndef EN_D6U
#define EN_D6U 1
#endif
#ifndef EN_D6D
#define EN_D6D 1
#endif
#ifndef EN_D7
#define EN_D7 1
#endif
struct Args { const float* in[16]; float* out; unsigned char* ws; int ph_lo, ph_hi; };
__global__ void __launch_bounds__(NWAVES * 64, 2) yoco_fwd(Args args) {
    extern __shared__ __attribute__((aligned(16))) unsigned char lds_raw[];
    LAS unsigned char* lds = (LAS unsigned char*)lds_raw;
    volatile LAS unsigned* MISC = (volatile LAS unsigned*)(lds + MISC_OFF);
    const int tid = threadIdx.x, lane = tid & 63, wave = __builtin_amdgcn_readfirstlane(tid >> 6);
    const int G = gridDim.x, bx = blockIdx.x, vcu = (G % 8 == 0) ? (bx % 8) * (G / 8) + bx / 8 : bx;
    const int gw = vcu * NWAVES + wave, NGW = G * NWAVES, gtid = vcu * NWAVES * 64 + tid, NGT = G * NWAVES * 64;
    const float* ln_g = args.in[14]; const float* ln_b = args.in[15];
    for (int u = tid; u < (LDS_BYTES - LDSCTL_OFF) / 4; u += NWAVES * 64) ((LAS unsigned*)(lds + LDSCTL_OFF))[u] = 0u;
    __syncthreads();
    XcdBarrier bar; bar.bar = (unsigned*)(args.ws + WS_CTL) + CW_BAR; bar.x = 0; bar.st = nullptr;
    if (!MK_PER_PHASE) bar = xcd_barrier_post((unsigned*)(args.ws + WS_CTL) + CW_BAR, MISC + 8);
    const int lo = args.ph_lo, hi = args.ph_hi;
#define IN(k) (lo <= (k) && (k) < hi)
#define FRESH_LANE() int ln_ = lane; asm volatile("" : "+v"(ln_)); unsigned char* ws_ = args.ws; asm volatile("" : "+s"(ws_)); int gw_ = gw, vcu_ = vcu, bx_ = bx; asm volatile("" : "+s"(gw_), "+s"(vcu_), "+s"(bx_))
#define x_in         (args.in[0])
#define gdn_w_in     (args.in[1])
#define gdn_conv_w   (args.in[2])
#define gdn_a_log    (args.in[3])
#define gdn_dt_bias  (args.in[4])
#define gdn_norm_w   (args.in[5])
#define gdn_w_out    (args.in[6])
#define diff_w_q     (args.in[7])
#define diff_lambda  (args.in[8])
#define diff_subln_w (args.in[9])
#define diff_w_o     (args.in[10])
#define shared_w_kv  (args.in[11])
#define mlp_w_up     (args.in[12])
#define mlp_w_down   (args.in[13])
#define ones  ((float*)(ws_ + WS_ONES))
#define zeros ((float*)(ws_ + WS_ZEROS))
#define mu    ((float*)(ws_ + WS_MU))
#define rstd  ((float*)(ws_ + WS_RSTD))
#define beta  ((float*)(ws_ + WS_BETA))
#define gdec  ((float*)(ws_ + WS_G))
#define halo  ((bf16*)(ws_ + WS_HALO))
#define WA    ((bf16*)(ws_ + WS_WA))
#define WB    ((bf16*)(ws_ + WS_WB))
#define attnb ((bf16*)(ws_ + WS_ATTN))
#define XB    ((bf16*)(ws_ + WS_XB))
#define Y     ((float*)(ws_ + WS_Y))
#define R1    ((bf16*)(ws_ + WS_R1))
#define Kb    (R1)
#define Vb    (R1 + QTR / 2)
#define Qb    (R1 + 2 * (QTR / 2))
#define O0    (R1 + 3 * (QTR / 2))
#define O1    (XB)
#define HID   (Qb)
#define SEAM(k) do { if (!MK_PER_PHASE && (k) + 1 < hi) xcd_barrier(bar); } while (0)

    if (EN_P0 && IN(0)) { FRESH_LANE();
        for (int i = gtid; i < DMODEL; i += NGT) { ones[i] = 1.f; zeros[i] = 0.f; }
        for (int i = gtid; i < MROWS; i += NGT) { mu[i] = 0.f; rstd[i] = 1.f; }
        for (int m = gw_; m < MROWS; m += NGW) row_to_bf16(x_in + (size_t)m * DMODEL, XB + (size_t)m * DMODEL, ln_);
        convert_w(lds, gw_, NGW, wave, ln_, gdn_w_in, DMODEL, GDN_PROJ, 0, GDN_PROJ, WA, 0);
        SEAM(0);
    }
    for (int l = 0; l < 2; ++l) {
        const int pb = 1 + 9 * l;
        if (EN_G1 && IN(pb + 0)) { FRESH_LANE();
            pg8::Gemm g{XB, WA, MROWS, GDN_MAIN, DMODEL, DMODEL}; pg8::StaticOrder S; S.init(MROWS, GDN_MAIN, G, bx_);
            pg8::EpiStore<0> E{R1, GDN_MAIN, 0, 0, -1, 1.f, halo};
            pg8::gemm_phase<pg8::EpiStore<0>, pg8::StaticOrder, PG8_ALIGN, PG8_SP2>(lds + RING_OFF, g, S, E);
            ba_proj(XB, WA, gdn_a_log + l * 16, gdn_dt_bias + l * 16, beta, gdec, gw_, NGW, ln_);
            SEAM(pb + 0);
        }
        if (EN_G2 && IN(pb + 1)) { FRESH_LANE(); gdn_chunk_phase(lds, R1, halo, beta, gdec, XB, attnb, gdn_conv_w + (size_t)l * 4 * CONVC, vcu_, G); SEAM(pb + 1); }
        if (EN_G3 && IN(pb + 2)) { FRESH_LANE(); gdn_scan_phase(lds, R1, XB, attnb, gdec, vcu_, G); SEAM(pb + 2); }
        if (EN_G4 && IN(pb + 3)) { FRESH_LANE();
            gdn_gate_phase(R1, gdn_norm_w + l * HD, gw_, NGW, ln_);
            convert_w(lds, gw_, NGW, wave, ln_, gdn_w_out + (size_t)l * DMODEL * DMODEL, DMODEL, DMODEL, 0, DMODEL, WA, 0);
            convert_w(lds, gw_, NGW, wave, ln_, mlp_w_up + (size_t)l * DMODEL * DFF, DMODEL, DFF, 0, DFF, WB, 0);
            SEAM(pb + 3);
        }
        if (EN_G5 && IN(pb + 4)) { FRESH_LANE();
            pg8::Gemm g{R1 + 4096, WA, MROWS, DMODEL, DMODEL, GDN_MAIN}; pg8::StaticOrder S; S.init(MROWS, DMODEL, G, bx_);
            const float* yin = (l == 0) ? x_in : Y; const float* xg = (l == 0) ? ones : ln_g + (size_t)((l - 1) * 2 + 1) * DMODEL; const float* xbt = (l == 0) ? zeros : ln_b + (size_t)((l - 1) * 2 + 1) * DMODEL;
            pg8::EpiResid E{yin, Y, mu, rstd, xg, xbt, DMODEL, ALPHA_RES};
            pg8::gemm_phase<pg8::EpiResid, pg8::StaticOrder, PG8_ALIGN, PG8_SP2>(lds + RING_OFF, g, S, E);
            SEAM(pb + 4);
        }
        const float* g1 = ln_g + (size_t)(l * 2) * DMODEL; const float* b1 = ln_b + (size_t)(l * 2) * DMODEL;
        if (EN_G6 && IN(pb + 5)) { FRESH_LANE();
            for (int m = gw_; m < MROWS; m += NGW) ln_row(Y + (size_t)m * DMODEL, g1, b1, mu + m, rstd + m, XB + (size_t)m * DMODEL, nullptr, ln_);
            convert_w(lds, gw_, NGW, wave, ln_, mlp_w_down + (size_t)l * DFF * DMODEL, DFF, DMODEL, 0, DMODEL, WA, 0);
            SEAM(pb + 5);
        }
        if (EN_G7 && IN(pb + 6)) { FRESH_LANE();
            pg8::Gemm g{XB, WB, MROWS, DFF, DMODEL, DMODEL}; pg8::StaticOrder S; S.init(MROWS, DFF, G, bx_);
            pg8::EpiStore<1> E{R1, DFF, 0, 0, -1, 1.f, nullptr};
            pg8::gemm_phase<pg8::EpiStore<1>, pg8::StaticOrder, PG8_ALIGN, PG8_SP2>(lds + RING_OFF, g, S, E);
            SEAM(pb + 6);
        }
        if (EN_G8 && IN(pb + 7)) { FRESH_LANE();
            pg8::Gemm g{R1, WA, MROWS, DMODEL, DFF, DFF}; pg8::StaticOrder S; S.init(MROWS, DMODEL, G, bx_);
            pg8::EpiResid E{Y, Y, mu, rstd, g1, b1, DMODEL, ALPHA_RES};
            pg8::gemm_phase<pg8::EpiResid, pg8::StaticOrder, PG8_ALIGN, PG8_SP2>(lds + RING_OFF, g, S, E);
            SEAM(pb + 7);
        }
        if (EN_G9 && IN(pb + 8)) { FRESH_LANE();
            const float* g2 = ln_g + (size_t)(l * 2 + 1) * DMODEL; const float* b2 = ln_b + (size_t)(l * 2 + 1) * DMODEL;
            for (int m = gw_; m < MROWS; m += NGW) ln_row(Y + (size_t)m * DMODEL, g2, b2, mu + m, rstd + m, XB + (size_t)m * DMODEL, nullptr, ln_);
            if (l == 0) convert_w(lds, gw_, NGW, wave, ln_, gdn_w_in + (size_t)DMODEL * GDN_PROJ, DMODEL, GDN_PROJ, 0, GDN_PROJ, WA, 0);
            else { convert_w(lds, gw_, NGW, wave, ln_, shared_w_kv, DMODEL, 2 * DMODEL, 0, 2 * DMODEL, WA, 0);
                   convert_w(lds, gw_, NGW, wave, ln_, diff_w_q, DMODEL, DMODEL, 0, DMODEL, WA, 2 * DMODEL); }
            SEAM(pb + 8);
        }
    }
    for (int j = 0; j < 2; ++j) {
        const int pb = 19 + 10 * j, L = 2 + j;
        const float* xg = ln_g + (size_t)((L - 1) * 2 + 1) * DMODEL; const float* xbt = ln_b + (size_t)((L - 1) * 2 + 1) * DMODEL;
        if (EN_D1 && IN(pb + 0)) { FRESH_LANE();
            const int N = (j == 0) ? 3 * DMODEL : DMODEL;
            pg8::Gemm g{XB, WA, MROWS, N, DMODEL, DMODEL}; pg8::StaticOrder S; S.init(MROWS, N, G, bx_);
            pg8::EpiStore<0> E{(j == 0) ? Kb : Qb, DMODEL, (j == 0) ? DMODEL : 0, QTR / 2, (j == 0) ? 2 : 0, attn_body::C2, nullptr};
            pg8::gemm_phase<pg8::EpiStore<0>, pg8::StaticOrder, PG8_ALIGN, PG8_SP2>(lds + RING_OFF, g, S, E);
            SEAM(pb + 0);
        }
        if (EN_D2 && IN(pb + 1)) { FRESH_LANE();
            const attn_body::AttnTensors AT{(const attn_body::bf16*)Qb, (const attn_body::bf16*)Kb, (const attn_body::bf16*)Vb, (attn_body::bf16*)O0, (attn_body::bf16*)O1};
            const attn_body::StaticOrder S(G, bx_);
            attn_body::attn_phase<attn_body::StaticOrder>((char*)lds_raw + RING_OFF, AT, S);
            SEAM(pb + 1);
        }
        if (EN_D3 && IN(pb + 2)) { FRESH_LANE();
            const float lambda_init = 0.8f - 0.6f * expf(-0.3f * (float)L);
            diff_combine_phase(O0, O1, Qb, diff_lambda + (size_t)j * 256, diff_subln_w + j * HD, lambda_init, gw_, NGW, ln_);
            convert_w(lds, gw_, NGW, wave, ln_, diff_w_o + (size_t)j * DMODEL * DMODEL, DMODEL, DMODEL, 0, DMODEL, WB, 0);
            convert_w(lds, gw_, NGW, wave, ln_, mlp_w_up + (size_t)L * DMODEL * DFF, DMODEL, DFF, 0, DFF, WA, 0);
            SEAM(pb + 2);
        }
        if (EN_D4 && IN(pb + 3)) { FRESH_LANE();
            pg8::Gemm g{Qb, WB, MROWS, DMODEL, DMODEL, DMODEL}; pg8::StaticOrder S; S.init(MROWS, DMODEL, G, bx_);
            pg8::EpiResid E{Y, Y, mu, rstd, xg, xbt, DMODEL, ALPHA_RES};
            pg8::gemm_phase<pg8::EpiResid, pg8::StaticOrder, PG8_ALIGN, PG8_SP2>(lds + RING_OFF, g, S, E);
            SEAM(pb + 3);
        }
        const float* g1 = ln_g + (size_t)(L * 2) * DMODEL; const float* b1 = ln_b + (size_t)(L * 2) * DMODEL;
        if (EN_D5 && IN(pb + 4)) { FRESH_LANE();
            for (int m = gw_; m < MROWS; m += NGW) ln_row(Y + (size_t)m * DMODEL, g1, b1, mu + m, rstd + m, XB + (size_t)m * DMODEL, nullptr, ln_);
            convert_w(lds, gw_, NGW, wave, ln_, mlp_w_down + (size_t)L * DFF * DMODEL, DFF, DMODEL, 0, DMODEL, WB, 0);
            SEAM(pb + 4);
        }
        for (int hf = 0; hf < 2; ++hf) {
            const size_t roff = (size_t)hf * (MROWS / 2);
            if (EN_D6U && IN(pb + 5 + 2 * hf)) { FRESH_LANE();
                pg8::Gemm g{XB + roff * DMODEL, WA, MROWS / 2, DFF, DMODEL, DMODEL}; pg8::StaticOrder S; S.init(MROWS / 2, DFF, G, bx_);
                pg8::EpiStore<1> E{HID, DFF, 0, 0, -1, 1.f, nullptr};
                pg8::gemm_phase<pg8::EpiStore<1>, pg8::StaticOrder, PG8_ALIGN, PG8_SP2>(lds + RING_OFF, g, S, E);
                SEAM(pb + 5 + 2 * hf);
            }
            if (EN_D6D && IN(pb + 6 + 2 * hf)) { FRESH_LANE();
                pg8::Gemm g{HID, WB, MROWS / 2, DMODEL, DFF, DFF}; pg8::StaticOrder S; S.init(MROWS / 2, DMODEL, G, bx_);
                pg8::EpiResid E{Y + roff * DMODEL, Y + roff * DMODEL, mu + roff, rstd + roff, g1, b1, DMODEL, ALPHA_RES};
                pg8::gemm_phase<pg8::EpiResid, pg8::StaticOrder, PG8_ALIGN, PG8_SP2>(lds + RING_OFF, g, S, E);
                SEAM(pb + 6 + 2 * hf);
            }
        }
        if (EN_D7 && IN(pb + 9)) { FRESH_LANE();
            const float* g2 = ln_g + (size_t)(L * 2 + 1) * DMODEL; const float* b2 = ln_b + (size_t)(L * 2 + 1) * DMODEL;
            if (j == 0) { for (int m = gw_; m < MROWS; m += NGW) ln_row(Y + (size_t)m * DMODEL, g2, b2, mu + m, rstd + m, XB + (size_t)m * DMODEL, nullptr, ln_);
                          convert_w(lds, gw_, NGW, wave, ln_, diff_w_q + (size_t)DMODEL * DMODEL, DMODEL, DMODEL, 0, DMODEL, WA, 0); }
            else { for (int m = gw_; m < MROWS; m += NGW) ln_row(Y + (size_t)m * DMODEL, g2, b2, mu + m, rstd + m, nullptr, args.out + (size_t)m * DMODEL, ln_); }
            SEAM(pb + 9);
        }
    }
#undef IN
#undef SEAM
}

extern "C" void kernel_launch(void* const* d_in, const int* in_sizes, int n_in, void* d_out, int out_size, void* d_ws, size_t ws_size, hipStream_t stream) {
    static int grid = 0;
    if (grid == 0) {
        if (n_in != 16 || in_sizes[0] != MROWS * DMODEL || out_size != MROWS * DMODEL || ws_size < WS_END) { fprintf(stderr, "kernel_launch: unexpected shapes / workspace (n_in %d, ws %zu < %zu); nothing launched\n", n_in, ws_size, (size_t)WS_END); grid = -1; return; }
        int dev = 0, cus = 0, per_cu = 0;
        if (hipGetDevice(&dev) != hipSuccess || hipDeviceGetAttribute(&cus, hipDeviceAttributeMultiprocessorCount, dev) != hipSuccess) { grid = -1; return; }
        if (hipFuncSetAttribute((const void*)yoco_fwd, hipFuncAttributeMaxDynamicSharedMemorySize, LDS_BYTES) != hipSuccess) { fprintf(stderr, "kernel_launch: hipFuncSetAttribute failed\n"); grid = -1; return; }
        if (hipOccupancyMaxActiveBlocksPerMultiprocessor(&per_cu, (const void*)yoco_fwd, NWAVES * 64, LDS_BYTES) != hipSuccess || per_cu < 1)
            fprintf(stderr, "kernel_launch: note: occupancy query reports %d workgroups per CU\n", per_cu);
        (void)hipGetLastError();
        grid = cus;
    }
    if (grid < 0) return;
    if (hipMemsetAsync((char*)d_ws + WS_CTL, 0, CTL_ZERO_BYTES, stream) != hipSuccess) return;
    Args a{};
    for (int i = 0; i < 16; ++i) a.in[i] = (const float*)d_in[i];
    a.out = (float*)d_out; a.ws = (unsigned char*)d_ws;
#if MK_PER_PHASE
    for (int k = 0; k < N_PHASES; ++k) { a.ph_lo = k; a.ph_hi = k + 1; hipLaunchKernelGGL(yoco_fwd, dim3(grid), dim3(NWAVES * 64), LDS_BYTES, stream, a); }
#else
    a.ph_lo = 0; a.ph_hi = N_PHASES;
    hipLaunchKernelGGL(yoco_fwd, dim3(grid), dim3(NWAVES * 64), LDS_BYTES, stream, a);
#endif
    const hipError_t le = hipPeekAtLastError();
    if (le != hipSuccess) fprintf(stderr, "kernel_launch: launch failed: %s\n", hipGetErrorName(le));
}
```

Baseline: 18.26 ms.

## Rework GDN chunk solve with MFMA blocks, prefetch raw inputs, pair LayerNorm rows

Several unrelated changes land together. The per-column 64-step triangular solve in the gated DeltaNet chunk phase becomes a 16x16 block inverse followed by small MFMA products, and the next unit's raw conv inputs are prefetched into registers while the current one computes. LayerNorm now processes two rows per wave, bf16 packing uses the compiler's vector conversion, weight transposes batch their global loads, and the residual epilogue loads gamma and beta per use instead of holding them. Per-phase repeat loops and a no-store probe path are added for timing, defaulting to a single pass; they add register pressure and complexity, and the bf16 rounding of the inverse blocks may shift numerics slightly.

```diff
diff --git a/kernel.hip b/kernel.hip
--- a/kernel.hip
+++ b/kernel.hip
@@ -52,7 +52,7 @@
 #pragma unroll
                         for (int e = 0; e < 4; ++e) { const float a = fmaxf(v0[e], 0.f), b = fmaxf(v1[e], 0.f); v0[e] = a * a; v1[e] = b * b; } }
                     v0 = v0 * sc; v1 = v1 * sc; u32x4 w; w.x = cvt_pk_bf16(v0[0], v0[1]); w.y = cvt_pk_bf16(v0[2], v0[3]); w.z = cvt_pk_bf16(v1[0], v1[1]); w.w = cvt_pk_bf16(v1[2], v1[3]);
-                    *(u32x4*)(rowp + bj * HALF) = w;
+                    if (O != nullptr) *(u32x4*)(rowp + bj * HALF) = w; else asm volatile("" :: "v"(w));
                     if (halo != nullptr && m == 3 && fr >= 13) { const int c = col0 + bj * HALF; if (c < 6144) *(u32x4*)(halo + ((size_t)(row >> 6) * 3 + (fr - 13)) * 6144 + c) = w; }
                 } }
     }
@@ -62,11 +62,6 @@
     const float* yin; float* yout; const float* mu; const float* rstd; const float* g; const float* b; int ldc; float alpha;
     __device__ __forceinline__ void operator()(const f32x4 (&acc)[2][2][4][2], const Unit& u, int wr, int wc, int fr, int fq) const {
         const int row0 = u.pm * BM + wr * 64 + fr; const int col0 = u.pn * BM + wc * 32 + 4 * fq;
-        f32x4 gv[2][2], bv[2][2];
-#pragma unroll
-        for (int bj = 0; bj < 2; ++bj)
-#pragma unroll
-            for (int n = 0; n < 2; ++n) { gv[bj][n] = *(const f32x4*)(g + col0 + bj * HALF + n * 16); bv[bj][n] = *(const f32x4*)(b + col0 + bj * HALF + n * 16); }
 #pragma unroll
         for (int ai = 0; ai < 2; ++ai)
 #pragma unroll
@@ -75,7 +70,8 @@
                 for (int bj = 0; bj < 2; ++bj)
 #pragma unroll
                     for (int n = 0; n < 2; ++n) { const f32x4 yv = *(const f32x4*)(yin + off + bj * HALF + n * 16);
-                        const f32x4 xv = ((yv - mr) * rs) * gv[bj][n] + bv[bj][n];
+                        const f32x4 gv = *(const f32x4*)(g + col0 + bj * HALF + n * 16), bv = *(const f32x4*)(b + col0 + bj * HALF + n * 16);
+                        const f32x4 xv = ((yv - mr) * rs) * gv + bv;
                         *(f32x4*)(yout + off + bj * HALF + n * 16) = xv * alpha + acc[ai][bj][m][n]; }
                 if (m & 1) asm volatile("" ::: "memory"); }
     }
@@ -482,8 +478,9 @@
 #define LDS_WAIT() asm volatile("s_waitcnt lgkmcnt(0)" ::: "memory")
 #define VM_WAIT() asm volatile("s_waitcnt vmcnt(0)" ::: "memory")
 #define WG_BAR() asm volatile("s_waitcnt lgkmcnt(0)\n\ts_barrier" ::: "memory")
-__device__ __forceinline__ unsigned f2bf(float f) { unsigned u = __builtin_bit_cast(unsigned, f); return (u + 0x7fffu + ((u >> 16) & 1u)) >> 16; }
-__device__ __forceinline__ unsigned pk2(float lo, float hi) { return f2bf(lo) | (f2bf(hi) << 16); }
+typedef float f32x2_t_ __attribute__((ext_vector_type(2))); typedef __bf16 bf16x2_t_ __attribute__((ext_vector_type(2)));
+__device__ __forceinline__ unsigned pk2(float lo, float hi) { f32x2_t_ v = {lo, hi}; bf16x2_t_ b = __builtin_convertvector(v, bf16x2_t_); return __builtin_bit_cast(unsigned, b); }
+__device__ __forceinline__ unsigned f2bf(float f) { return pk2(f, 0.f) & 0xffffu; }
 __device__ __forceinline__ float bflo(unsigned w) { return __builtin_bit_cast(float, w << 16); }
 __device__ __forceinline__ float bfhi(unsigned w) { return __builtin_bit_cast(float, w & 0xffff0000u); }
 __device__ __forceinline__ float bf2f(bf16 h) { return __builtin_bit_cast(float, (unsigned)h << 16); }
@@ -566,8 +563,11 @@
 }
 __device__ __forceinline__ void transpose_item(const float* W, int K, int ldw, int n_begin, int nblk, bf16* WT, int row_off, LAS float* scr, int item, int lane) {
     const int kb = item / nblk, nb = item % nblk, k0 = 64 * kb, n0 = 32 * nb;
-#pragma unroll 8
-    for (int i = 0; i < 32; ++i) { const int kk = 2 * i + (lane >> 5); scr[kk * 33 + (lane & 31)] = W[(size_t)(k0 + kk) * ldw + n_begin + n0 + (lane & 31)]; }
+    float wv[32];
+#pragma unroll
+    for (int i = 0; i < 32; ++i) wv[i] = W[(size_t)(k0 + 2 * i + (lane >> 5)) * ldw + n_begin + n0 + (lane & 31)];
+#pragma unroll
+    for (int i = 0; i < 32; ++i) scr[(2 * i + (lane >> 5)) * 33 + (lane & 31)] = wv[i];
     LDS_WAIT(); asm volatile("" ::: "memory");
     const int c = lane & 7;
 #pragma unroll
@@ -601,6 +601,35 @@
     for (int j = 0; j < 8; ++j) { const f32x4 o = (v[j] * rs) * gr[64 * j] + br[64 * j];
         if (xbrow) { v2u w; w.x = pk2(o.x, o.y); w.y = pk2(o.z, o.w); ((GAS v2u*)xbrow + lane)[64 * j] = w; }
         if (outrow) ((GAS f32x4*)outrow + lane)[64 * j] = o; }
+}
+
+__device__ __forceinline__ void ln_pass(const float* y, const float* g, const float* b, float* mu, float* rstd, bf16* xb, float* outf, int gw, int NGW, int lane) {
+    for (int m = gw; m < MROWS; m += 2 * NGW) {
+        const int m1 = m + NGW;
+        if (m1 >= MROWS) { ln_row(y + (size_t)m * DMODEL, g, b, mu + m, rstd + m, xb ? xb + (size_t)m * DMODEL : nullptr, outf ? outf + (size_t)m * DMODEL : nullptr, lane); continue; }
+        const GAS f32x4* y0 = (const GAS f32x4*)(y + (size_t)m * DMODEL) + lane; const GAS f32x4* y1 = (const GAS f32x4*)(y + (size_t)m1 * DMODEL) + lane;
+        f32x4 v0[8], v1[8]; float s0 = 0.f, s1 = 0.f;
+#pragma unroll
+        for (int j = 0; j < 8; ++j) { v0[j] = y0[64 * j]; v1[j] = y1[64 * j]; }
+#pragma unroll
+        for (int j = 0; j < 8; ++j) { s0 += (v0[j].x + v0[j].y) + (v0[j].z + v0[j].w); s1 += (v1[j].x + v1[j].y) + (v1[j].z + v1[j].w); }
+#pragma unroll
+        for (int o = 1; o < 64; o <<= 1) { s0 += __shfl_xor(s0, o); s1 += __shfl_xor(s1, o); }
+        const float mean0 = s0 * (1.f / DMODEL), mean1 = s1 * (1.f / DMODEL); float q0 = 0.f, q1 = 0.f;
+#pragma unroll
+        for (int j = 0; j < 8; ++j) { v0[j] = v0[j] - mean0; v1[j] = v1[j] - mean1;
+            q0 += (v0[j].x * v0[j].x + v0[j].y * v0[j].y) + (v0[j].z * v0[j].z + v0[j].w * v0[j].w); q1 += (v1[j].x * v1[j].x + v1[j].y * v1[j].y) + (v1[j].z * v1[j].z + v1[j].w * v1[j].w); }
+#pragma unroll
+        for (int o = 1; o < 64; o <<= 1) { q0 += __shfl_xor(q0, o); q1 += __shfl_xor(q1, o); }
+        const float rs0 = 1.f / sqrtf(q0 * (1.f / DMODEL) + LN_EPS), rs1 = 1.f / sqrtf(q1 * (1.f / DMODEL) + LN_EPS);
+        if (lane == 0) { mu[m] = mean0; rstd[m] = rs0; mu[m1] = mean1; rstd[m1] = rs1; }
+        const GAS f32x4* gr = (const GAS f32x4*)g + lane; const GAS f32x4* br = (const GAS f32x4*)b + lane;
+#pragma unroll
+        for (int j = 0; j < 8; ++j) { const f32x4 gg = gr[64 * j], bb = br[64 * j]; const f32x4 o0 = (v0[j] * rs0) * gg + bb, o1 = (v1[j] * rs1) * gg + bb;
+            if (xb) { v2u w0, w1; w0.x = pk2(o0.x, o0.y); w0.y = pk2(o0.z, o0.w); w1.x = pk2(o1.x, o1.y); w1.y = pk2(o1.z, o1.w);
+                ((GAS v2u*)(xb + (size_t)m * DMODEL) + lane)[64 * j] = w0; ((GAS v2u*)(xb + (size_t)m1 * DMODEL) + lane)[64 * j] = w1; }
+            if (outf) { ((GAS f32x4*)(outf + (size_t)m * DMODEL) + lane)[64 * j] = o0; ((GAS f32x4*)(outf + (size_t)m1 * DMODEL) + lane)[64 * j] = o1; } }
+    }
 }
 #define MFMA32(a, b, c) __builtin_amdgcn_mfma_f32_32x32x16_bf16((a), (b), (c), 0, 0, 0)
 
@@ -625,27 +654,44 @@
     }
 }
 
+typedef short bf16x4 __attribute__((ext_vector_type(4)));
+#define MFMA16K16(a, b, c) __builtin_amdgcn_mfma_f32_16x16x16bf16_1k((a), (b), (c), 0, 0, 0)
 constexpr int G2_TS = 136;
-constexpr int G2_AS = 68, G2_A = 0, G2_GC = G2_A + 64 * G2_AS * 4, G2_BT = G2_GC + 256, G2_Q = G2_BT + 256, G2_K = G2_Q + 64 * G2_TS * 2, G2_V = G2_K + 64 * G2_TS * 2, G2_END = G2_V + 64 * G2_TS * 2;
+constexpr int G2_AS = 68, G2_ANS = 72;
+constexpr int G2_A = 0, G2_GC = G2_A + 64 * G2_AS * 4, G2_BT = G2_GC + 256, G2_AN = G2_BT + 256, G2_TB = G2_AN + 64 * G2_ANS * 2, G2_Q = G2_TB + 2048, G2_K = G2_Q + 64 * G2_TS * 2, G2_V = G2_K + 64 * G2_TS * 2,
+              G2_W = G2_V + 64 * G2_TS * 2, G2_END = G2_W + 64 * G2_TS * 2;
 static_assert(G2_END <= RING_BYTES, "G2 LDS");
-__device__ __forceinline__ void gdn_chunk_phase(LAS unsigned char* lds, bf16* p, const bf16* halo, const float* beta, float* g, bf16* wbuf, bf16* attn, const float* conv_w, int vcu, int G) {
+__device__ __forceinline__ bf16x4 pack4(f32x4 v) { v2u w; w.x = pk2(v[0], v[1]); w.y = pk2(v[2], v[3]); return __builtin_bit_cast(bf16x4, w); }
+__device__ __forceinline__ void gdn_chunk_phase(LAS unsigned char* lds, bf16* p, const bf16* halo, const float* beta, float* g, bf16* wbuf, bf16* attn, const float* conv_w, int vcu, int G, bf16* palt = nullptr) {
+#define G2_ST(off) ((palt ? palt + ((size_t)(off) & 0x7ffffffull) : p + (size_t)(off)))
     int tid_ = threadIdx.x; asm volatile("" : "+v"(tid_));
-    const int tid = tid_, lane = tid & 63, wid = __builtin_amdgcn_readfirstlane(tid >> 6), r32 = lane & 31, hi = lane >> 5;
-    LAS bf16* Qs = (LAS bf16*)(lds + G2_Q); LAS bf16* Ks = (LAS bf16*)(lds + G2_K); LAS bf16* Vs = (LAS bf16*)(lds + G2_V);
+    const int tid0 = tid_, lane0 = tid0 & 63, wid0 = __builtin_amdgcn_readfirstlane(tid0 >> 6);
+    LAS bf16* Qs = (LAS bf16*)(lds + G2_Q); LAS bf16* Ks = (LAS bf16*)(lds + G2_K); LAS bf16* Vs = (LAS bf16*)(lds + G2_V); LAS bf16* Ws = (LAS bf16*)(lds + G2_W);
     LAS float* As = (LAS float*)(lds + G2_A); LAS float* gcs = (LAS float*)(lds + G2_GC); LAS float* bts = (LAS float*)(lds + G2_BT);
-    asm volatile("" : "+v"(Qs), "+v"(Ks), "+v"(Vs), "+v"(As), "+v"(gcs), "+v"(bts));
+    LAS bf16* An = (LAS bf16*)(lds + G2_AN); LAS bf16* Tb = (LAS bf16*)(lds + G2_TB);
+    asm volatile("" : "+v"(Qs), "+v"(Ks), "+v"(Vs), "+v"(Ws), "+v"(As), "+v"(gcs), "+v"(bts), "+v"(An), "+v"(Tb));
+    v4u rawv[3][5]; float gpre = 0.f, bpre = 0.f;
+#define G2_LOAD_RAW(uu, LN, WD) do { const int cg_ = (uu) >> 4, h_ = (uu) & 15, n_ = cg_ & 63; const size_t r0_ = (size_t)cg_ * 64; const int cgp_l = (LN) & 15, tA_l = 8 * (WD) + 2 * ((LN) >> 4); \
+        _Pragma("unroll") for (int X = 0; X < 3; ++X) { const int col_ = X * 2048 + h_ * HD + 8 * cgp_l; \
+            _Pragma("unroll") for (int rr = 0; rr < 5; ++rr) { const int rel = tA_l - 3 + rr; v4u v = {0u, 0u, 0u, 0u}; \
+                if (rel >= 0) v = *(const v4u*)(p + (r0_ + rel) * GDN_MAIN + col_); \
+                else if (n_ > 0) v = *(const v4u*)(halo + ((size_t)(cg_ - 1) * 3 + (rel + 3)) * CONVC + col_); \
+                rawv[X][rr] = v; } } \
+        if ((WD) == 0) { gpre = g[(r0_ + (LN)) * 16 + h_]; bpre = beta[(r0_ + (LN)) * 16 + h_]; } } while (0)
+    if (vcu < NCG * NHEADS) G2_LOAD_RAW(vcu, lane0, wid0);
     for (int u = vcu; u < NCG * NHEADS; u += G) {
-        const int cg = u >> 4, h = u & 15, n = cg & 63; const size_t row0 = (size_t)cg * 64;
+        const int cg = u >> 4, h = u & 15; const size_t row0 = (size_t)cg * 64;
+        int tl_ = tid0; asm volatile("" : "+v"(tl_));
+        const int tid = tl_, lane = tid & 63, wid = __builtin_amdgcn_readfirstlane(tid >> 6), r32 = lane & 31, hi = lane >> 5;
         {
             const int cgp = lane & 15, sub = lane >> 4, tA = 8 * wid + 2 * sub;
 #pragma unroll
             for (int X = 0; X < 3; ++X) {
                 const int col = X * 2048 + h * HD + 8 * cgp;
                 float raw[5][8];
-#pragma unroll
-                for (int rr = 0; rr < 5; ++rr) { const int rel = tA - 3 + rr; v4u v = {0u, 0u, 0u, 0u};
-                    if (rel >= 0) v = *(const v4u*)(p + (row0 + rel) * GDN_MAIN + col);
-                    else if (n > 0) v = *(const v4u*)(halo + ((size_t)(cg - 1) * 3 + (rel + 3)) * CONVC + col);
+                asm volatile("" : "+v"(rawv[X][0]), "+v"(rawv[X][1]), "+v"(rawv[X][2]), "+v"(rawv[X][3]), "+v"(rawv[X][4]));
+#pragma unroll
+                for (int rr = 0; rr < 5; ++rr) { const v4u v = rawv[X][rr];
                     raw[rr][0] = bflo(v.x); raw[rr][1] = bfhi(v.x); raw[rr][2] = bflo(v.y); raw[rr][3] = bfhi(v.y); raw[rr][4] = bflo(v.z); raw[rr][5] = bfhi(v.z); raw[rr][6] = bflo(v.w); raw[rr][7] = bfhi(v.w); }
                 float o0[8], o1[8];
 #pragma unroll
@@ -664,15 +710,17 @@
                 v4u w0, w1; w0.x = pk2(o0[0], o0[1]); w0.y = pk2(o0[2], o0[3]); w0.z = pk2(o0[4], o0[5]); w0.w = pk2(o0[6], o0[7]);
                 w1.x = pk2(o1[0], o1[1]); w1.y = pk2(o1[2], o1[3]); w1.z = pk2(o1[4], o1[5]); w1.w = pk2(o1[6], o1[7]);
                 *(LAS v4u*)(T + tA * G2_TS + 8 * cgp) = w0; *(LAS v4u*)(T + (tA + 1) * G2_TS + 8 * cgp) = w1;
+                asm volatile("" ::: "memory");
             }
             if (wid == 0) {
-                float gv = g[(row0 + lane) * 16 + h];
+                float gv = gpre;
 #pragma unroll
                 for (int o = 1; o < 64; o <<= 1) { const float t = __shfl_up(gv, o); if (lane >= o) gv += t; }
-                gcs[lane] = gv; bts[lane] = beta[(row0 + lane) * 16 + h]; g[(row0 + lane) * 16 + h] = gv;
+                gcs[lane] = gv; bts[lane] = bpre; if (!palt) g[(row0 + lane) * 16 + h] = gv;
             }
         }
         __syncthreads();
+        if (u + G < NCG * NHEADS) G2_LOAD_RAW(u + G, lane, wid);
         {
             const int rb = (wid >> 1) & 1, cb = wid & 1; const bool isA = wid < 4;
             f32x16 acc = {};
@@ -682,67 +730,94 @@
                 for (int s = 0; s < 8; ++s) acc = MFMA32(*(const LAS bf16x8*)(Ar + 16 * s), *(const LAS bf16x8*)(Br + 16 * s), acc);
             }
             const int j = 32 * cb + r32; const float gj = gcs[j];
-            bf16* at = attn + (size_t)u * 4096;
+            bf16* at = palt ? palt + (((size_t)u * 4096 + 0x4000000ull) & 0x7ffffffull) : attn + (size_t)u * 4096;
 #pragma unroll
             for (int r = 0; r < 16; ++r) { const int i = 32 * rb + (r & 3) + 8 * (r >> 2) + 4 * hi; const float gi = gcs[i];
-                if (isA) { const float d = (i > j) ? __expf(gi - gj) : 0.f; As[i * G2_AS + j] = (i > j) ? bts[i] * acc[r] * d : 0.f; }
+                if (isA) { const float d = (i > j) ? __expf(gi - gj) : 0.f; const float a = (i > j) ? bts[i] * acc[r] * d : 0.f; As[i * G2_AS + j] = a; An[i * G2_ANS + j] = (bf16)f2bf(-a); }
                 else { const float d = (i >= j) ? __expf(gi - gj) : 0.f; at[i * 64 + j] = (bf16)f2bf((i >= j) ? acc[r] * d : 0.f); } }
         }
         __syncthreads();
-        if (wid < 4) {
-            const int c = tid; float x[64]; const bool isK = c >= 128;
-            const LAS bf16* src = isK ? Ks + (c - 128) : Vs + c;
-#pragma unroll
-            for (int i = 0; i < 64; ++i) { x[i] = bts[i] * bf2f(src[i * G2_TS]); if ((i & 7) == 7) asm volatile("" ::: "memory"); }
-            if (isK) {
-#pragma unroll
-                for (int i = 0; i < 64; ++i) { x[i] *= __expf(gcs[i]); if ((i & 7) == 7) asm volatile("" ::: "memory"); }
+        if (wid == 0) {
+            const int b = lane >> 4, c = lane & 15; float t[16];
+            const LAS float* Ab = As + (16 * b) * G2_AS + 16 * b;
+#pragma unroll
+            for (int i = 0; i < 16; ++i) {
+                float ti = (i == c) ? 1.f : 0.f;
+#pragma unroll
+                for (int j4 = 0; j4 < (i + 3) / 4; ++j4) { const f32x4 a = *(const LAS f32x4*)(Ab + i * G2_AS + 4 * j4);
+#pragma unroll
+                    for (int k = 0; k < 4; ++k) if (4 * j4 + k < i) ti -= a[k] * t[4 * j4 + k]; }
+                t[i] = ti;
             }
 #pragma unroll
-            for (int i = 1; i < 64; ++i) {
-                float xi = x[i];
-#pragma unroll
-                for (int j4 = 0; j4 < (i + 3) / 4; ++j4) { const f32x4 a = *(const LAS f32x4*)(As + i * G2_AS + 4 * j4);
-#pragma unroll
-                    for (int k = 0; k < 4; ++k) if (4 * j4 + k < i) xi -= a[k] * x[4 * j4 + k]; }
-                x[i] = xi;
-                asm volatile("" ::: "memory");
+            for (int i = 0; i < 16; ++i) Tb[b * 256 + i * 16 + c] = (bf16)f2bf(t[i]);
+        } else if (wid < 5) {
+            const int tt = tid - 64, cgp = tt & 15, r0 = tt >> 4;
+#pragma unroll
+            for (int r = 0; r < 4; ++r) { const int i = r0 + 16 * r; const float e = __expf(gcs[i]); const v4u v = *(const LAS v4u*)(Qs + i * G2_TS + 8 * cgp); v4u w;
+                w.x = pk2(bflo(v.x) * e, bfhi(v.x) * e); w.y = pk2(bflo(v.y) * e, bfhi(v.y) * e); w.z = pk2(bflo(v.z) * e, bfhi(v.z) * e); w.w = pk2(bflo(v.w) * e, bfhi(v.w) * e);
+                *(v4u*)G2_ST((row0 + i) * GDN_MAIN + h * HD + 8 * cgp) = w; }
+        } else {
+            const float gl = gcs[63];
+            for (int task = tid - 320; task < 256; task += 192) { const int dk = task & 127, th = task >> 7;
+                bf16* dst = G2_ST((row0 + (dk >> 1)) * GDN_MAIN + 2048 + h * HD + (dk & 1) * 64 + 32 * th);
+#pragma unroll
+                for (int q = 0; q < 4; ++q) { float v[8];
+#pragma unroll
+                    for (int k = 0; k < 8; ++k) { const int tk = 32 * th + 8 * q + k; v[k] = bf2f(Ks[tk * G2_TS + dk]) * __expf(gl - gcs[tk]); }
+                    v4u w; w.x = pk2(v[0], v[1]); w.y = pk2(v[2], v[3]); w.z = pk2(v[4], v[5]); w.w = pk2(v[6], v[7]); *(v4u*)(dst + 8 * q) = w; } }
+        }
+        __syncthreads();
+        {
+            const int nl = lane & 15, q = lane >> 4; const bool isK = wid >= 4;
+            float rsc[16];
+#pragma unroll
+            for (int b = 0; b < 4; ++b)
+#pragma unroll
+                for (int r = 0; r < 4; ++r) { const int row = 16 * b + 4 * q + r; rsc[4 * b + r] = isK ? bts[row] * __expf(gcs[row]) : bts[row]; }
+            bf16x4 Tq[4], Aq[6];
+#pragma unroll
+            for (int b = 0; b < 4; ++b) Tq[b] = *(const LAS bf16x4*)(Tb + b * 256 + nl * 16 + 4 * q);
+            Aq[0] = *(const LAS bf16x4*)(An + (16 + nl) * G2_ANS + 4 * q);
+            Aq[1] = *(const LAS bf16x4*)(An + (32 + nl) * G2_ANS + 4 * q);      Aq[2] = *(const LAS bf16x4*)(An + (32 + nl) * G2_ANS + 16 + 4 * q);
+            Aq[3] = *(const LAS bf16x4*)(An + (48 + nl) * G2_ANS + 4 * q);      Aq[4] = *(const LAS bf16x4*)(An + (48 + nl) * G2_ANS + 16 + 4 * q);   Aq[5] = *(const LAS bf16x4*)(An + (48 + nl) * G2_ANS + 32 + 4 * q);
+#pragma unroll
+            for (int t = 0; t < 2; ++t) {
+                const int cc = 32 * (wid & 3) + 16 * t + nl;
+                const LAS bf16* src = (isK ? Ks : Vs) + cc;
+                f32x4 R[4];
+#pragma unroll
+                for (int b = 0; b < 4; ++b)
+#pragma unroll
+                    for (int r = 0; r < 4; ++r) R[b][r] = rsc[4 * b + r] * bf2f(src[(16 * b + 4 * q + r) * G2_TS]);
+                const f32x4 z4 = {0.f, 0.f, 0.f, 0.f};
+                const f32x4 y0 = MFMA16K16(Tq[0], pack4(R[0]), z4); const bf16x4 y0b = pack4(y0);
+                f32x4 c1 = MFMA16K16(Aq[0], y0b, R[1]);
+                const f32x4 y1 = MFMA16K16(Tq[1], pack4(c1), z4); const bf16x4 y1b = pack4(y1);
+                f32x4 c2 = MFMA16K16(Aq[1], y0b, R[2]); c2 = MFMA16K16(Aq[2], y1b, c2);
+                const f32x4 y2 = MFMA16K16(Tq[2], pack4(c2), z4); const bf16x4 y2b = pack4(y2);
+                f32x4 c3 = MFMA16K16(Aq[3], y0b, R[3]); c3 = MFMA16K16(Aq[4], y1b, c3); c3 = MFMA16K16(Aq[5], y2b, c3);
+                const f32x4 y3 = MFMA16K16(Tq[3], pack4(c3), z4); const bf16x4 y3b = pack4(y3);
+                if (!isK) {
+                    bf16* dst = G2_ST((row0 + (cc & 63)) * GDN_MAIN + 4096 + h * HD + (cc >> 6) * 64 + 4 * q);
+                    *(bf16x4*)(dst) = y0b; *(bf16x4*)(dst + 16) = y1b; *(bf16x4*)(dst + 32) = y2b; *(bf16x4*)(dst + 48) = y3b;
+                } else {
+#pragma unroll
+                    for (int r = 0; r < 4; ++r) { Ws[(4 * q + r) * G2_TS + cc] = (bf16)y0b[r]; Ws[(16 + 4 * q + r) * G2_TS + cc] = (bf16)y1b[r]; Ws[(32 + 4 * q + r) * G2_TS + cc] = (bf16)y2b[r]; Ws[(48 + 4 * q + r) * G2_TS + cc] = (bf16)y3b[r]; }
+                }
             }
-            if (c < 128) {
-                bf16* dst = p + (row0 + (c & 63)) * GDN_MAIN + 4096 + h * HD + (c >> 6) * 64;
-#pragma unroll
-                for (int q = 0; q < 8; ++q) { v4u w; w.x = pk2(x[8 * q], x[8 * q + 1]); w.y = pk2(x[8 * q + 2], x[8 * q + 3]); w.z = pk2(x[8 * q + 4], x[8 * q + 5]); w.w = pk2(x[8 * q + 6], x[8 * q + 7]); *(v4u*)(dst + 8 * q) = w; }
-            } else {
-                bf16* dst = wbuf + row0 * DMODEL + h * HD + (c - 128);
-#pragma unroll
-                for (int i = 0; i < 64; ++i) dst[(size_t)i * DMODEL] = (bf16)f2bf(x[i]);
-            }
-        } else {
-            const int tt = tid - 256;
-            {
-                const int cgp = tt & 15, r0 = tt >> 4;
-#pragma unroll
-                for (int r = 0; r < 4; ++r) { const int i = r0 + 16 * r; const float e = __expf(gcs[i]); const v4u v = *(const LAS v4u*)(Qs + i * G2_TS + 8 * cgp); v4u w;
-                    w.x = pk2(bflo(v.x) * e, bfhi(v.x) * e); w.y = pk2(bflo(v.y) * e, bfhi(v.y) * e); w.z = pk2(bflo(v.z) * e, bfhi(v.z) * e); w.w = pk2(bflo(v.w) * e, bfhi(v.w) * e);
-                    *(v4u*)(p + (row0 + i) * GDN_MAIN + h * HD + 8 * cgp) = w; }
-            }
-            {
-                const int dk = tt & 127, th = tt >> 7; const float gl = gcs[63];
-                bf16* dst = p + (row0 + (dk >> 1)) * GDN_MAIN + 2048 + h * HD + (dk & 1) * 64 + 32 * th;
-#pragma unroll
-                for (int q = 0; q < 4; ++q) { float v[8];
-#pragma unroll
-                    for (int k = 0; k < 8; ++k) { const int tk = 32 * th + 8 * q + k; v[k] = bf2f(Ks[tk * G2_TS + dk]) * __expf(gl - gcs[tk]); }
-                    v4u w; w.x = pk2(v[0], v[1]); w.y = pk2(v[2], v[3]); w.z = pk2(v[4], v[5]); w.w = pk2(v[6], v[7]); *(v4u*)(dst + 8 * q) = w; }
-            }
         }
         __syncthreads();
-    }
+#pragma unroll
+        for (int k = 0; k < 2; ++k) { const int ch = tid + 512 * k, i = ch >> 4, c8 = ch & 15; *(v4u*)((palt ? palt + (((row0 + i) * DMODEL + h * HD + 8 * c8) & 0x7ffffffull) : wbuf + (row0 + i) * DMODEL + h * HD + 8 * c8)) = *(const LAS v4u*)(Ws + i * G2_TS + 8 * c8); }
+    }
+#undef G2_ST
+#undef G2_LOAD_RAW
 }
 
 constexpr int G3_STS = 136, G3_VTS = 72;
 constexpr int G3_ST = 0, G3_VT = 64 * G3_STS * 2, G3_END = G3_VT + 64 * G3_VTS * 2;
-__device__ __forceinline__ void gdn_scan_phase(LAS unsigned char* lds, bf16* p, const bf16* wbuf, const bf16* attn, const float* g, int vcu, int G) {
+__device__ __forceinline__ void gdn_scan_phase(LAS unsigned char* lds, bf16* p, const bf16* wbuf, const bf16* attn, const float* g, int vcu, int G, bf16* oalt = nullptr) {
     int tid_ = threadIdx.x; asm volatile("" : "+v"(tid_));
     const int tid = tid_, lane = tid & 63, wid = __builtin_amdgcn_readfirstlane(tid >> 6), r32 = lane & 31, hi = lane >> 5;
     const int role = wid >> 2, a = (wid >> 1) & 1, bb = wid & 1, r = wid >> 1;
@@ -758,7 +833,7 @@
         const bf16* kBase = p + (size_t)(dkr >> 1) * GDN_MAIN + 2048 + h * HD + (dkr & 1) * 64 + 8 * hi;
         const bf16* uBase = p + (size_t)(32 * bb + r32) * GDN_MAIN + 4096 + h * HD + e * 64 + 32 * a + 4 * hi;
         const bf16* pBase = attn + (size_t)(32 * a + r32) * 64 + 8 * hi;
-        bf16* oBase = p + 4096 + h * HD + e * 64 + 32 * bb + r32;
+        bf16* oBase = (oalt ? oalt : p + 4096) + h * HD + e * 64 + 32 * bb + r32; const size_t oPitch = oalt ? DMODEL : GDN_MAIN;
         const LAS bf16* sRd = ST + (32 * bb + r32) * G3_STS + 8 * hi; const LAS bf16* vRd = VT + (32 * bb + r32) * G3_VTS + 8 * hi;
         LAS bf16* vWr = VT + (32 * bb + r32) * G3_VTS + 32 * a + 4 * hi; LAS bf16* sWr = ST + (32 * bb + r32) * G3_STS + 32 * r + 4 * hi;
 #define G3_LOAD_A(nn) do { const size_t row0_ = (size_t)b * SEQ + (size_t)(nn) * 64; \
@@ -795,7 +870,7 @@
 #pragma unroll
                 for (int s = 0; s < 4; ++s) acc_ = MFMA32(Pf[s], Vf_[s], acc_);
 #pragma unroll
-                for (int rr = 0; rr < 16; ++rr) oBase[(row0_ + 32 * a + (rr & 3) + 8 * (rr >> 2) + 4 * hi) * GDN_MAIN] = (bf16)f2bf(acc_[rr]);
+                for (int rr = 0; rr < 16; ++rr) oBase[(row0_ + 32 * a + (rr & 3) + 8 * (rr >> 2) + 4 * hi) * oPitch] = (bf16)f2bf(acc_[rr]);
             }
             Sacc = Sacc * dd;
 #pragma unroll
@@ -812,7 +887,7 @@
     }
 }
 
-__device__ __forceinline__ void gdn_gate_phase(bf16* p, const float* norm_w, int gw, int NGW, int lane) {
+__device__ __forceinline__ void gdn_gate_phase(bf16* p, const float* norm_w, int gw, int NGW, int lane, bf16* oalt = nullptr) {
     for (int m = gw; m < MROWS; m += NGW) {
         bf16* orow = p + (size_t)m * GDN_MAIN + 4096; const bf16* zrow = p + (size_t)m * GDN_MAIN + 6144;
 #pragma unroll
@@ -827,7 +902,7 @@
             const f32x4 wa = *(const f32x4*)(norm_w + (col & 127)), wb = *(const f32x4*)(norm_w + (col & 127) + 4);
 #pragma unroll
             for (int c = 0; c < 8; ++c) o[c] = o[c] * rs * (c < 4 ? wa[c] : wb[c - 4]) * silu_f(z[c]);
-            v4u w; w.x = pk2(o[0], o[1]); w.y = pk2(o[2], o[3]); w.z = pk2(o[4], o[5]); w.w = pk2(o[6], o[7]); *(v4u*)(orow + col) = w; }
+            v4u w; w.x = pk2(o[0], o[1]); w.y = pk2(o[2], o[3]); w.z = pk2(o[4], o[5]); w.w = pk2(o[6], o[7]); *(v4u*)((oalt ? oalt + (size_t)m * DMODEL : orow) + col) = w; }
     }
 }
 
@@ -909,6 +984,63 @@
 #endif
 #ifndef EN_D7
 #define EN_D7 1
+#endif
+#ifndef REP_P0
+#define REP_P0 1
+#endif
+#ifndef REP_G1
+#define REP_G1 1
+#endif
+#ifndef REP_G2
+#define REP_G2 1
+#endif
+#ifndef REP_G3
+#define REP_G3 1
+#endif
+#ifndef REP_G4
+#define REP_G4 1
+#endif
+#ifndef REP_G5
+#define REP_G5 1
+#endif
+#ifndef REP_G6
+#define REP_G6 1
+#endif
+#ifndef REP_G7
+#define REP_G7 1
+#endif
+#ifndef REP_G8
+#define REP_G8 1
+#endif
+#ifndef REP_G9
+#define REP_G9 1
+#endif
+#ifndef REP_D1
+#define REP_D1 1
+#endif
+#ifndef REP_D2
+#define REP_D2 1
+#endif
+#ifndef REP_D3
+#define REP_D3 1
+#endif
+#ifndef REP_D4
+#define REP_D4 1
+#endif
+#ifndef REP_D5
+#define REP_D5 1
+#endif
+#ifndef REP_D6U
+#define REP_D6U 1
+#endif
+#ifndef REP_D6D
+#define REP_D6D 1
+#endif
+#ifndef REP_D7
+#define REP_D7 1
+#endif
+#ifndef PROBE_NOSTORE
+#define PROBE_NOSTORE 0
 #endif
 struct Args { const float* in[16]; float* out; unsigned char* ws; int ph_lo, ph_hi; };
 __global__ void __launch_bounds__(NWAVES * 64, 2) yoco_fwd(Args args) {
@@ -961,7 +1093,7 @@
 #define HID   (Qb)
 #define SEAM(k) do { if (!MK_PER_PHASE && (k) + 1 < hi) xcd_barrier(bar); } while (0)
 
-    if (EN_P0 && IN(0)) { FRESH_LANE();
+    for (int rep_ = 0; rep_ < REP_P0; ++rep_) if (EN_P0 && IN(0)) { FRESH_LANE();
         for (int i = gtid; i < DMODEL; i += NGT) { ones[i] = 1.f; zeros[i] = 0.f; }
         for (int i = gtid; i < MROWS; i += NGT) { mu[i] = 0.f; rstd[i] = 1.f; }
         for (int m = gw_; m < MROWS; m += NGW) row_to_bf16(x_in + (size_t)m * DMODEL, XB + (size_t)m * DMODEL, ln_);
@@ -970,49 +1102,49 @@
     }
     for (int l = 0; l < 2; ++l) {
         const int pb = 1 + 9 * l;
-        if (EN_G1 && IN(pb + 0)) { FRESH_LANE();
+        for (int rep_ = 0; rep_ < REP_G1; ++rep_) if (EN_G1 && IN(pb + 0)) { FRESH_LANE();
             pg8::Gemm g{XB, WA, MROWS, GDN_MAIN, DMODEL, DMODEL}; pg8::StaticOrder S; S.init(MROWS, GDN_MAIN, G, bx_);
             pg8::EpiStore<0> E{R1, GDN_MAIN, 0, 0, -1, 1.f, halo};
             pg8::gemm_phase<pg8::EpiStore<0>, pg8::StaticOrder, PG8_ALIGN, PG8_SP2>(lds + RING_OFF, g, S, E);
             ba_proj(XB, WA, gdn_a_log + l * 16, gdn_dt_bias + l * 16, beta, gdec, gw_, NGW, ln_);
             SEAM(pb + 0);
         }
-        if (EN_G2 && IN(pb + 1)) { FRESH_LANE(); gdn_chunk_phase(lds, R1, halo, beta, gdec, XB, attnb, gdn_conv_w + (size_t)l * 4 * CONVC, vcu_, G); SEAM(pb + 1); }
-        if (EN_G3 && IN(pb + 2)) { FRESH_LANE(); gdn_scan_phase(lds, R1, XB, attnb, gdec, vcu_, G); SEAM(pb + 2); }
-        if (EN_G4 && IN(pb + 3)) { FRESH_LANE();
-            gdn_gate_phase(R1, gdn_norm_w + l * HD, gw_, NGW, ln_);
+        for (int rep_ = 0; rep_ < REP_G2; ++rep_) if (EN_G2 && IN(pb + 1)) { FRESH_LANE(); gdn_chunk_phase(lds, R1, halo, beta, gdec, XB, attnb, gdn_conv_w + (size_t)l * 4 * CONVC, vcu_, G, (rep_ + 1 < REP_G2) ? (bf16*)args.out : nullptr); SEAM(pb + 1); }
+        for (int rep_ = 0; rep_ < REP_G3; ++rep_) if (EN_G3 && IN(pb + 2)) { FRESH_LANE(); gdn_scan_phase(lds, R1, XB, attnb, gdec, vcu_, G, (rep_ + 1 < REP_G3) ? (bf16*)args.out : nullptr); SEAM(pb + 2); }
+        for (int rep_ = 0; rep_ < REP_G4; ++rep_) if (EN_G4 && IN(pb + 3)) { FRESH_LANE();
+            gdn_gate_phase(R1, gdn_norm_w + l * HD, gw_, NGW, ln_, (rep_ + 1 < REP_G4) ? (bf16*)args.out : nullptr);
             convert_w(lds, gw_, NGW, wave, ln_, gdn_w_out + (size_t)l * DMODEL * DMODEL, DMODEL, DMODEL, 0, DMODEL, WA, 0);
             convert_w(lds, gw_, NGW, wave, ln_, mlp_w_up + (size_t)l * DMODEL * DFF, DMODEL, DFF, 0, DFF, WB, 0);
             SEAM(pb + 3);
         }
-        if (EN_G5 && IN(pb + 4)) { FRESH_LANE();
+        for (int rep_ = 0; rep_ < REP_G5; ++rep_) if (EN_G5 && IN(pb + 4)) { FRESH_LANE();
             pg8::Gemm g{R1 + 4096, WA, MROWS, DMODEL, DMODEL, GDN_MAIN}; pg8::StaticOrder S; S.init(MROWS, DMODEL, G, bx_);
             const float* yin = (l == 0) ? x_in : Y; const float* xg = (l == 0) ? ones : ln_g + (size_t)((l - 1) * 2 + 1) * DMODEL; const float* xbt = (l == 0) ? zeros : ln_b + (size_t)((l - 1) * 2 + 1) * DMODEL;
-            pg8::EpiResid E{yin, Y, mu, rstd, xg, xbt, DMODEL, ALPHA_RES};
+            pg8::EpiResid E{yin, (rep_ + 1 < REP_G5) ? args.out : Y, mu, rstd, xg, xbt, DMODEL, ALPHA_RES};
             pg8::gemm_phase<pg8::EpiResid, pg8::StaticOrder, PG8_ALIGN, PG8_SP2>(lds + RING_OFF, g, S, E);
             SEAM(pb + 4);
         }
         const float* g1 = ln_g + (size_t)(l * 2) * DMODEL; const float* b1 = ln_b + (size_t)(l * 2) * DMODEL;
-        if (EN_G6 && IN(pb + 5)) { FRESH_LANE();
-            for (int m = gw_; m < MROWS; m += NGW) ln_row(Y + (size_t)m * DMODEL, g1, b1, mu + m, rstd + m, XB + (size_t)m * DMODEL, nullptr, ln_);
+        for (int rep_ = 0; rep_ < REP_G6; ++rep_) if (EN_G6 && IN(pb + 5)) { FRESH_LANE();
+            ln_pass(Y, g1, b1, mu, rstd, XB, nullptr, gw_, NGW, ln_);
             convert_w(lds, gw_, NGW, wave, ln_, mlp_w_down + (size_t)l * DFF * DMODEL, DFF, DMODEL, 0, DMODEL, WA, 0);
             SEAM(pb + 5);
         }
-        if (EN_G7 && IN(pb + 6)) { FRESH_LANE();
+        for (int rep_ = 0; rep_ < REP_G7; ++rep_) if (EN_G7 && IN(pb + 6)) { FRESH_LANE();
             pg8::Gemm g{XB, WB, MROWS, DFF, DMODEL, DMODEL}; pg8::StaticOrder S; S.init(MROWS, DFF, G, bx_);
             pg8::EpiStore<1> E{R1, DFF, 0, 0, -1, 1.f, nullptr};
             pg8::gemm_phase<pg8::EpiStore<1>, pg8::StaticOrder, PG8_ALIGN, PG8_SP2>(lds + RING_OFF, g, S, E);
             SEAM(pb + 6);
         }
-        if (EN_G8 && IN(pb + 7)) { FRESH_LANE();
+        for (int rep_ = 0; rep_ < REP_G8; ++rep_) if (EN_G8 && IN(pb + 7)) { FRESH_LANE();
             pg8::Gemm g{R1, WA, MROWS, DMODEL, DFF, DFF}; pg8::StaticOrder S; S.init(MROWS, DMODEL, G, bx_);
-            pg8::EpiResid E{Y, Y, mu, rstd, g1, b1, DMODEL, ALPHA_RES};
+            pg8::EpiResid E{Y, (rep_ + 1 < REP_G8) ? args.out : Y, mu, rstd, g1, b1, DMODEL, ALPHA_RES};
             pg8::gemm_phase<pg8::EpiResid, pg8::StaticOrder, PG8_ALIGN, PG8_SP2>(lds + RING_OFF, g, S, E);
             SEAM(pb + 7);
         }
-        if (EN_G9 && IN(pb + 8)) { FRESH_LANE();
+        for (int rep_ = 0; rep_ < REP_G9; ++rep_) if (EN_G9 && IN(pb + 8)) { FRESH_LANE();
             const float* g2 = ln_g + (size_t)(l * 2 + 1) * DMODEL; const float* b2 = ln_b + (size_t)(l * 2 + 1) * DMODEL;
-            for (int m = gw_; m < MROWS; m += NGW) ln_row(Y + (size_t)m * DMODEL, g2, b2, mu + m, rstd + m, XB + (size_t)m * DMODEL, nullptr, ln_);
+            ln_pass(Y, g2, b2, mu, rstd, XB, nullptr, gw_, NGW, ln_);
             if (l == 0) convert_w(lds, gw_, NGW, wave, ln_, gdn_w_in + (size_t)DMODEL * GDN_PROJ, DMODEL, GDN_PROJ, 0, GDN_PROJ, WA, 0);
             else { convert_w(lds, gw_, NGW, wave, ln_, shared_w_kv, DMODEL, 2 * DMODEL, 0, 2 * DMODEL, WA, 0);
                    convert_w(lds, gw_, NGW, wave, ln_, diff_w_q, DMODEL, DMODEL, 0, DMODEL, WA, 2 * DMODEL); }
@@ -1022,58 +1154,58 @@
     for (int j = 0; j < 2; ++j) {
         const int pb = 19 + 10 * j, L = 2 + j;
         const float* xg = ln_g + (size_t)((L - 1) * 2 + 1) * DMODEL; const float* xbt = ln_b + (size_t)((L - 1) * 2 + 1) * DMODEL;
-        if (EN_D1 && IN(pb + 0)) { FRESH_LANE();
+        for (int rep_ = 0; rep_ < REP_D1; ++rep_) if (EN_D1 && IN(pb + 0)) { FRESH_LANE();
             const int N = (j == 0) ? 3 * DMODEL : DMODEL;
             pg8::Gemm g{XB, WA, MROWS, N, DMODEL, DMODEL}; pg8::StaticOrder S; S.init(MROWS, N, G, bx_);
             pg8::EpiStore<0> E{(j == 0) ? Kb : Qb, DMODEL, (j == 0) ? DMODEL : 0, QTR / 2, (j == 0) ? 2 : 0, attn_body::C2, nullptr};
             pg8::gemm_phase<pg8::EpiStore<0>, pg8::StaticOrder, PG8_ALIGN, PG8_SP2>(lds + RING_OFF, g, S, E);
             SEAM(pb + 0);
         }
-        if (EN_D2 && IN(pb + 1)) { FRESH_LANE();
+        for (int rep_ = 0; rep_ < REP_D2; ++rep_) if (EN_D2 && IN(pb + 1)) { FRESH_LANE();
             const attn_body::AttnTensors AT{(const attn_body::bf16*)Qb, (const attn_body::bf16*)Kb, (const attn_body::bf16*)Vb, (attn_body::bf16*)O0, (attn_body::bf16*)O1};
             const attn_body::StaticOrder S(G, bx_);
             attn_body::attn_phase<attn_body::StaticOrder>((char*)lds_raw + RING_OFF, AT, S);
             SEAM(pb + 1);
         }
-        if (EN_D3 && IN(pb + 2)) { FRESH_LANE();
+        for (int rep_ = 0; rep_ < REP_D3; ++rep_) if (EN_D3 && IN(pb + 2)) { FRESH_LANE();
             const float lambda_init = 0.8f - 0.6f * expf(-0.3f * (float)L);
             diff_combine_phase(O0, O1, Qb, diff_lambda + (size_t)j * 256, diff_subln_w + j * HD, lambda_init, gw_, NGW, ln_);
             convert_w(lds, gw_, NGW, wave, ln_, diff_w_o + (size_t)j * DMODEL * DMODEL, DMODEL, DMODEL, 0, DMODEL, WB, 0);
             convert_w(lds, gw_, NGW, wave, ln_, mlp_w_up + (size_t)L * DMODEL * DFF, DMODEL, DFF, 0, DFF, WA, 0);
             SEAM(pb + 2);
         }
-        if (EN_D4 && IN(pb + 3)) { FRESH_LANE();
+        for (int rep_ = 0; rep_ < REP_D4; ++rep_) if (EN_D4 && IN(pb + 3)) { FRESH_LANE();
             pg8::Gemm g{Qb, WB, MROWS, DMODEL, DMODEL, DMODEL}; pg8::StaticOrder S; S.init(MROWS, DMODEL, G, bx_);
-            pg8::EpiResid E{Y, Y, mu, rstd, xg, xbt, DMODEL, ALPHA_RES};
+            pg8::EpiResid E{Y, (rep_ + 1 < REP_D4) ? args.out : Y, mu, rstd, xg, xbt, DMODEL, ALPHA_RES};
             pg8::gemm_phase<pg8::EpiResid, pg8::StaticOrder, PG8_ALIGN, PG8_SP2>(lds + RING_OFF, g, S, E);
             SEAM(pb + 3);
         }
         const float* g1 = ln_g + (size_t)(L * 2) * DMODEL; const float* b1 = ln_b + (size_t)(L * 2) * DMODEL;
-        if (EN_D5 && IN(pb + 4)) { FRESH_LANE();
-            for (int m = gw_; m < MROWS; m += NGW) ln_row(Y + (size_t)m * DMODEL, g1, b1, mu + m, rstd + m, XB + (size_t)m * DMODEL, nullptr, ln_);
+        for (int rep_ = 0; rep_ < REP_D5; ++rep_) if (EN_D5 && IN(pb + 4)) { FRESH_LANE();
+            ln_pass(Y, g1, b1, mu, rstd, XB, nullptr, gw_, NGW, ln_);
             convert_w(lds, gw_, NGW, wave, ln_, mlp_w_down + (size_t)L * DFF * DMODEL, DFF, DMODEL, 0, DMODEL, WB, 0);
             SEAM(pb + 4);
         }
         for (int hf = 0; hf < 2; ++hf) {
             const size_t roff = (size_t)hf * (MROWS / 2);
-            if (EN_D6U && IN(pb + 5 + 2 * hf)) { FRESH_LANE();
+            for (int rep_ = 0; rep_ < REP_D6U; ++rep_) if (EN_D6U && IN(pb + 5 + 2 * hf)) { FRESH_LANE();
                 pg8::Gemm g{XB + roff * DMODEL, WA, MROWS / 2, DFF, DMODEL, DMODEL}; pg8::StaticOrder S; S.init(MROWS / 2, DFF, G, bx_);
-                pg8::EpiStore<1> E{HID, DFF, 0, 0, -1, 1.f, nullptr};
+                pg8::EpiStore<1> E{(PROBE_NOSTORE && rep_ + 1 < REP_D6U) ? (bf16*)nullptr : HID, DFF, 0, 0, -1, 1.f, nullptr};
                 pg8::gemm_phase<pg8::EpiStore<1>, pg8::StaticOrder, PG8_ALIGN, PG8_SP2>(lds + RING_OFF, g, S, E);
                 SEAM(pb + 5 + 2 * hf);
             }
-            if (EN_D6D && IN(pb + 6 + 2 * hf)) { FRESH_LANE();
+            for (int rep_ = 0; rep_ < REP_D6D; ++rep_) if (EN_D6D && IN(pb + 6 + 2 * hf)) { FRESH_LANE();
                 pg8::Gemm g{HID, WB, MROWS / 2, DMODEL, DFF, DFF}; pg8::StaticOrder S; S.init(MROWS / 2, DMODEL, G, bx_);
-                pg8::EpiResid E{Y + roff * DMODEL, Y + roff * DMODEL, mu + roff, rstd + roff, g1, b1, DMODEL, ALPHA_RES};
+                pg8::EpiResid E{Y + roff * DMODEL, ((rep_ + 1 < REP_D6D) ? args.out : Y) + roff * DMODEL, mu + roff, rstd + roff, g1, b1, DMODEL, ALPHA_RES};
                 pg8::gemm_phase<pg8::EpiResid, pg8::StaticOrder, PG8_ALIGN, PG8_SP2>(lds + RING_OFF, g, S, E);
                 SEAM(pb + 6 + 2 * hf);
             }
         }
-        if (EN_D7 && IN(pb + 9)) { FRESH_LANE();
+        for (int rep_ = 0; rep_ < REP_D7; ++rep_) if (EN_D7 && IN(pb + 9)) { FRESH_LANE();
             const float* g2 = ln_g + (size_t)(L * 2 + 1) * DMODEL; const float* b2 = ln_b + (size_t)(L * 2 + 1) * DMODEL;
-            if (j == 0) { for (int m = gw_; m < MROWS; m += NGW) ln_row(Y + (size_t)m * DMODEL, g2, b2, mu + m, rstd + m, XB + (size_t)m * DMODEL, nullptr, ln_);
+            if (j == 0) { ln_pass(Y, g2, b2, mu, rstd, XB, nullptr, gw_, NGW, ln_);
                           convert_w(lds, gw_, NGW, wave, ln_, diff_w_q + (size_t)DMODEL * DMODEL, DMODEL, DMODEL, 0, DMODEL, WA, 0); }
-            else { for (int m = gw_; m < MROWS; m += NGW) ln_row(Y + (size_t)m * DMODEL, g2, b2, mu + m, rstd + m, nullptr, args.out + (size_t)m * DMODEL, ln_); }
+            else { ln_pass(Y, g2, b2, mu, rstd, nullptr, args.out, gw_, NGW, ln_); }
             SEAM(pb + 9);
         }
     }
```

Measured after the change: 17.19 ms. -5.9%, faster.
